# Kernel tuning notes

Measured on AMD Instinct MI355X. Metric: run time of the kernel, lower is better.

The kernel has to match this reference:

```python
"""Two-layer conditioned hybrid decoder trunk.

Layer 0 (even): adaLN-modulated RMSNorm, then ONE combined input projection
whose columns are split between a short gated convolution mixer (A, 8 channel
groups of 64) and an HGRN2 gated linear recurrence with state expansion
(B, 4 heads, 128x128 state per head, chunkwise form). The two outputs are
concatenated and sent through ONE output projection, followed by a gated
residual add and an adaLN-modulated squared-ReLU MLP.
Layer 1 (odd): adaLN-modulated RMSNorm, gMLP-style chunked spatial gating
(C, 4 head groups, 128x128 causal position-mixing matrix per group), gated
residual add, squared-ReLU MLP. A final RMSNorm closes the trunk.

Inputs: x (BATCH, SEQ, D_MODEL) float32, c (BATCH, D_MODEL) float32, params.
Output: (BATCH, SEQ, D_MODEL).
"""
import jax, jax.numpy as jnp
from jax import lax
import numpy as np

D_MODEL = 1024
BATCH = 8
SEQ = 4096
DEPTH = 2

N_EVEN = (DEPTH + 1) // 2
N_ODD = DEPTH // 2
EPS = 1e-6
A_WIDTH = D_MODEL // 2
CONV_WIDTH = 3
B_WIDTH = D_MODEL // 2
HG_HEADS = 4
HG_DK = B_WIDTH // HG_HEADS
HG_DV = B_WIDTH // HG_HEADS
HG_CHUNK = 64
IN0_SIZES = (A_WIDTH, A_WIDTH, A_WIDTH, B_WIDTH, B_WIDTH, B_WIDTH, B_WIDTH)
IN0_COLS = sum(IN0_SIZES)
IN0_SPLITS = tuple(int(s) for s in np.cumsum(IN0_SIZES)[:-1])
GM_WIDTH = D_MODEL
GM_GROUPS = 4
GM_CHUNK = 128
D_FF = 4 * D_MODEL


def rmsnorm(x, g):
    xf = x.astype(jnp.float32)
    inv = lax.rsqrt(jnp.mean(xf * xf, axis=-1, keepdims=True) + EPS)
    return (xf * inv).astype(x.dtype) * g


def layernorm(x, g, b):
    xf = x.astype(jnp.float32)
    mu = jnp.mean(xf, axis=-1, keepdims=True)
    xc = xf - mu
    inv = lax.rsqrt(jnp.mean(xc * xc, axis=-1, keepdims=True) + EPS)
    return (xc * inv).astype(x.dtype) * g + b


def ada_modulation(c, w, b):
    m = jnp.einsum('bd,de->be', jax.nn.silu(c), w) + b
    return jnp.split(m[:, None, :], 6, axis=-1)


def short_conv_mixer(gate_b, gate_c, h, w_conv, b_conv):
    z = gate_c * h
    s = z.shape[1]
    zp = jnp.pad(z, ((0, 0), (CONV_WIDTH - 1, 0), (0, 0)))
    conv = b_conv
    for tap in range(CONV_WIDTH):
        conv = conv + zp[:, tap:tap + s, :] * w_conv[tap]
    return gate_b * conv


def hgrn2_mixer(q, f_logit, i, g, lower_bound, gain):
    f32 = jnp.float32
    bsz, s, _ = q.shape
    n_chunks = s // HG_CHUNK
    lb = lower_bound.astype(f32)
    f = lb + (1.0 - lb) * jax.nn.sigmoid(f_logit.astype(f32))
    log_f = jnp.log(f)
    k = 1.0 - f

    def to_chunks(t, d):
        return t.reshape(bsz, n_chunks, HG_CHUNK, HG_HEADS, d).transpose(1, 0, 3, 2, 4)

    qc = to_chunks(q.astype(f32), HG_DK)
    kc = to_chunks(k, HG_DK)
    lfc = to_chunks(log_f, HG_DK)
    vc = to_chunks(i.astype(f32), HG_DV)
    causal = jnp.tril(jnp.ones((HG_CHUNK, HG_CHUNK), dtype=bool))[:, :, None]

    def step(state, inp):
        qb, kb, lfb, vb = inp
        cum = jnp.cumsum(lfb, axis=2)
        o_inter = jnp.einsum('bhck,bhkv->bhcv', qb * jnp.exp(cum), state)
        diff = cum[:, :, :, None, :] - cum[:, :, None, :, :]
        decay = jnp.exp(jnp.where(causal, diff, -jnp.inf))
        scores = jnp.einsum('bhtk,bhtsk,bhsk->bhts', qb, decay, kb)
        o_intra = jnp.einsum('bhts,bhsv->bhtv', scores, vb)
        last = cum[:, :, -1:, :]
        k_dec = kb * jnp.exp(last - cum)
        new_state = (jnp.exp(last[:, :, 0, :])[..., None] * state
                     + jnp.einsum('bhck,bhcv->bhkv', k_dec, vb))
        return new_state, o_inter + o_intra

    s0 = jnp.zeros((bsz, HG_HEADS, HG_DK, HG_DV), f32)
    _, o = lax.scan(step, s0, (qc, kc, lfc, vc))
    o = o.transpose(1, 0, 3, 2, 4).reshape(bsz, s, HG_HEADS, HG_DV)
    o = o * lax.rsqrt(jnp.mean(o * o, axis=-1, keepdims=True) + EPS)
    o = o.reshape(bsz, s, HG_HEADS * HG_DV) * gain.astype(f32) * jax.nn.silu(g.astype(f32))
    return o.astype(q.dtype)


def spatial_gating_mixer(z, ln_g, ln_b, w_s, b_s):
    u, v = jnp.split(z, 2, axis=-1)
    v = layernorm(v, ln_g, ln_b)
    bsz, s, e = v.shape
    vc = v.reshape(bsz, s // GM_CHUNK, GM_CHUNK, GM_GROUPS, e // GM_GROUPS)
    mask = jnp.tril(jnp.ones((GM_CHUNK, GM_CHUNK), dtype=w_s.dtype))
    w = w_s * mask
    mixed = jnp.einsum('gts,bnsgd->bntgd', w, vc) + b_s.T[None, None, :, :, None]
    return u * mixed.reshape(bsz, s, e)


def setup_inputs(seed: int = 0) -> dict:
    key = jax.random.key(seed)
    ks = jax.random.split(key, 24)
    nrm = jax.random.normal
    D = D_MODEL
    inp = {}
    inp["x"] = nrm(ks[0], (BATCH, SEQ, D), jnp.float32)
    inp["c"] = nrm(ks[1], (BATCH, D), jnp.float32)
    inp["ada_w"] = nrm(ks[2], (DEPTH, D, 6 * D), jnp.float32) * D ** -0.5
    inp["ada_b"] = nrm(ks[3], (DEPTH, 6 * D), jnp.float32) * 0.02
    inp["norm_mix_g"] = 1.0 + 0.02 * nrm(ks[4], (DEPTH, D), jnp.float32)
    inp["norm_ffn_g"] = 1.0 + 0.02 * nrm(ks[5], (DEPTH, D), jnp.float32)
    inp["w_in0"] = nrm(ks[6], (N_EVEN, D, IN0_COLS), jnp.float32) * D ** -0.5
    inp["conv_w"] = nrm(ks[7], (N_EVEN, CONV_WIDTH, A_WIDTH), jnp.float32) * CONV_WIDTH ** -0.5
    inp["conv_b"] = 0.02 * nrm(ks[8], (N_EVEN, A_WIDTH), jnp.float32)
    inp["hg_lb"] = 0.5 * nrm(ks[9], (DEPTH + 1, B_WIDTH), jnp.float32)
    inp["hg_gain"] = 1.0 + 0.02 * nrm(ks[10], (N_EVEN, B_WIDTH), jnp.float32)
    inp["w_out0"] = nrm(ks[11], (N_EVEN, A_WIDTH + B_WIDTH, D), jnp.float32) * (A_WIDTH + B_WIDTH) ** -0.5
    inp["w_in1"] = nrm(ks[12], (N_ODD, D, 2 * GM_WIDTH), jnp.float32) * D ** -0.5
    inp["b_in1"] = 0.02 * nrm(ks[13], (N_ODD, 2 * GM_WIDTH), jnp.float32)
    inp["gm_ln_g"] = 1.0 + 0.02 * nrm(ks[14], (N_ODD, GM_WIDTH), jnp.float32)
    inp["gm_ln_b"] = 0.02 * nrm(ks[15], (N_ODD, GM_WIDTH), jnp.float32)
    inp["gm_ws"] = nrm(ks[16], (N_ODD, GM_GROUPS, GM_CHUNK, GM_CHUNK), jnp.float32) * GM_CHUNK ** -0.5
    inp["gm_bs"] = 1.0 + 0.02 * nrm(ks[17], (N_ODD, GM_GROUPS, GM_CHUNK), jnp.float32)
    inp["w_out1"] = nrm(ks[18], (N_ODD, GM_WIDTH, D), jnp.float32) * GM_WIDTH ** -0.5
    inp["w_ff1"] = nrm(ks[19], (DEPTH, D, D_FF), jnp.float32) * D ** -0.5
    inp["w_ff2"] = nrm(ks[20], (DEPTH, D_FF, D), jnp.float32) * D_FF ** -0.5
    inp["final_g"] = 1.0 + 0.02 * nrm(ks[21], (D,), jnp.float32)
    return inp


def reference(x, c, ada_w, ada_b, norm_mix_g, norm_ffn_g, w_in0, conv_w, conv_b,
              hg_lb, hg_gain, w_out0, w_in1, b_in1, gm_ln_g, gm_ln_b, gm_ws, gm_bs,
              w_out1, w_ff1, w_ff2, final_g):
    lower_bounds = jnp.cumsum(jax.nn.softmax(hg_lb.astype(jnp.float32), axis=0), axis=0)
    for layer in range(DEPTH):
        sh1, sc1, g1, sh2, sc2, g2 = ada_modulation(c, ada_w[layer], ada_b[layer])
        h = rmsnorm(x, norm_mix_g[layer]) * (1.0 + sc1) + sh1
        j = layer // 2
        if layer % 2 == 0:
            p = jnp.einsum('bsd,de->bse', h, w_in0[j])
            a_b, a_c, a_h, b_q, b_f, b_i, b_g = jnp.split(p, IN0_SPLITS, axis=-1)
            y_a = short_conv_mixer(a_b, a_c, a_h, conv_w[j], conv_b[j])
            y_b = hgrn2_mixer(b_q, b_f, b_i, b_g, lower_bounds[layer], hg_gain[j])
            y = jnp.einsum('bse,ed->bsd', jnp.concatenate([y_a, y_b], axis=-1), w_out0[j])
        else:
            z = jax.nn.gelu(jnp.einsum('bsd,de->bse', h, w_in1[j]) + b_in1[j])
            y = spatial_gating_mixer(z, gm_ln_g[j], gm_ln_b[j], gm_ws[j], gm_bs[j])
            y = jnp.einsum('bse,ed->bsd', y, w_out1[j])
        x = x + g1 * y
        h = rmsnorm(x, norm_ffn_g[layer]) * (1.0 + sc2) + sh2
        hid = jnp.square(jax.nn.relu(jnp.einsum('bsd,df->bsf', h, w_ff1[layer])))
        x = x + g2 * jnp.einsum('bsf,fd->bsd', hid, w_ff2[layer])
    return rmsnorm(x, final_g)
```

## Files before the change

kernel.hip:

```cpp
#include <hip/hip_runtime.h>
#include <hip/hip_cooperative_groups.h>
#include <cstdio>
#include <cstdint>
namespace cg = cooperative_groups;
namespace pg8 {
#define PG8_LAS __attribute__((address_space(3)))
typedef unsigned short bf16_t;
typedef short bf16x8 __attribute__((ext_vector_type(8)));
typedef float f32x4 __attribute__((ext_vector_type(4)));
typedef unsigned u32x4 __attribute__((ext_vector_type(4)));
constexpr int BM = 256, BK = 64, HALF = 128, HTB = HALF * BK * 2  , STAGE_BYTES = 8 * HTB, NXCD = 8, WGM = 8;

__host__ __device__ __forceinline__ int lds_byte(int r, int c) { const int st = (r >> 4) * 2 + (c >> 5), rr = r & 15, cc = c & 31, ob = rr * 64 + cc * 2; return st * 1024 + (ob ^ (((ob >> 9) & 1) << 5)); }
__host__ __device__ __forceinline__ void stage_rc(int b, int& R, int& C) { const int st = b / 1024, sb = b % 1024, swz = sb ^ (((sb >> 9) & 1) << 5); R = (st >> 1) * 16 + swz / 64; C = (st & 1) * 32 + (swz % 64) / 2; }
__host__ __device__ __forceinline__ int perm32(int rho) { const int n = rho >> 4, i = rho & 15; return 8 * (i >> 2) + 4 * n + (i & 3); }

struct Unit { int pm, pn; };
struct Gemm { const bf16_t* A; const bf16_t* Bt; int M, N, K; };

struct StaticOrder {
    int nM, nN, nwg, G, c;
    __host__ __device__ void init(int M, int N, int G_, int c_) { nM = M / BM; nN = N / BM; nwg = nM * nN; G = G_; c = c_; }
    __host__ __device__ bool next(int i, Unit& u) const {
        const long L = (long)i * G + c; if (L >= nwg) return false;
        int wgid = (int)L; { const int q = nwg / NXCD, r = nwg % NXCD, xcd = wgid % NXCD, off = wgid / NXCD; wgid = (xcd < r ? xcd * (q + 1) : r * (q + 1) + (xcd - r) * q) + off; }
        const int nig = WGM * nN, gid = wgid / nig, fm = gid * WGM, gsz = (nM - fm) < WGM ? (nM - fm) : WGM;
        u.pm = fm + ((wgid % nig) % gsz); u.pn = (wgid % nig) / gsz; return true;
    }
    __device__ __forceinline__ void a_ready(const Unit&) const {}
    __device__ __forceinline__ void done(const Unit&) const {}
};

typedef float f32x2c_t __attribute__((ext_vector_type(2)));
typedef __bf16 bf16x2c_t __attribute__((ext_vector_type(2)));
__device__ __forceinline__ unsigned cvt_pk_bf16(float lo, float hi) { const f32x2c_t v = {lo, hi}; const bf16x2c_t b = __builtin_convertvector(v, bf16x2c_t); return __builtin_bit_cast(unsigned, b); }
typedef float f32x2 __attribute__((ext_vector_type(2)));
__device__ __forceinline__ float gelu_tanh(float x) {
    const float u = 0.7978845608f * (x + 0.044715f * x * x * x);
    const float e = __builtin_amdgcn_exp2f(-2.0f * 1.4426950408889634f * u);
    return x * __builtin_amdgcn_rcpf(1.0f + e);
}
template <int ACT> struct EpiBf16 {
    static constexpr bool PERM = true, AFTER_DRAIN = false;
    bf16_t* O; int ldc; const float* bias;
    __device__ __forceinline__ void operator()(const f32x4 (&acc)[2][2][4][2], const Unit& u, int wr, int wc, int fr, int fq) const {
        const int row0 = u.pm * BM + wr * 64 + fr; const int col0 = u.pn * BM + wc * 32 + 8 * fq;
        f32x4 bv[2][2];
#pragma unroll
        for (int bj = 0; bj < 2; ++bj)
#pragma unroll
            for (int n = 0; n < 2; ++n) bv[bj][n] = bias ? *(const f32x4*)(bias + col0 + bj * HALF + 4 * n) : (f32x4){0.f, 0.f, 0.f, 0.f};
#pragma unroll
        for (int ai = 0; ai < 2; ++ai)
#pragma unroll
            for (int m = 0; m < 4; ++m) { bf16_t* rowp = O + (size_t)(row0 + ai * HALF + m * 16) * ldc + col0;
#pragma unroll
                for (int bj = 0; bj < 2; ++bj) { f32x4 v0 = acc[ai][bj][m][0] + bv[bj][0], v1 = acc[ai][bj][m][1] + bv[bj][1];
                    if (ACT == 1) {
#pragma unroll
                        for (int i = 0; i < 4; ++i) { v0[i] = gelu_tanh(v0[i]); v1[i] = gelu_tanh(v1[i]); } }
                    if (ACT == 2) {
#pragma unroll
                        for (int i = 0; i < 4; ++i) { const float a = fmaxf(v0[i], 0.f), b = fmaxf(v1[i], 0.f); v0[i] = a * a; v1[i] = b * b; } }
                    u32x4 w; w.x = cvt_pk_bf16(v0[0], v0[1]); w.y = cvt_pk_bf16(v0[2], v0[3]); w.z = cvt_pk_bf16(v1[0], v1[1]); w.w = cvt_pk_bf16(v1[2], v1[3]);
                    *(u32x4*)(rowp + bj * HALF) = w; } }
    }
};
struct EpiResGate {
    static constexpr bool PERM = false, AFTER_DRAIN = false;
    const float* base; float* out; const float* gate;
    __device__ __forceinline__ void operator()(const f32x4 (&acc)[2][2][4][2], const Unit& u, int wr, int wc, int fr, int fq) const {
        const int row0 = u.pm * BM + wr * 64 + fr; const int col0 = u.pn * BM + wc * 32 + 4 * fq; const int b = u.pm >> 4;
        f32x4 gv[2][2];
#pragma unroll
        for (int bj = 0; bj < 2; ++bj)
#pragma unroll
            for (int n = 0; n < 2; ++n) gv[bj][n] = *(const f32x4*)(gate + (size_t)b * 6144 + col0 + bj * HALF + n * 16);
#pragma unroll
        for (int ai = 0; ai < 2; ++ai) {
            f32x4 bs[4][2][2];
#pragma unroll
            for (int m = 0; m < 4; ++m) { const size_t off = (size_t)(row0 + ai * HALF + m * 16) * 1024 + col0;
#pragma unroll
                for (int bj = 0; bj < 2; ++bj)
#pragma unroll
                    for (int n = 0; n < 2; ++n) bs[m][bj][n] = *(const f32x4*)(base + off + bj * HALF + n * 16); }
#pragma unroll
            for (int m = 0; m < 4; ++m) { const size_t off = (size_t)(row0 + ai * HALF + m * 16) * 1024 + col0;
#pragma unroll
                for (int bj = 0; bj < 2; ++bj)
#pragma unroll
                    for (int n = 0; n < 2; ++n) *(f32x4*)(out + off + bj * HALF + n * 16) = bs[m][bj][n] + gv[bj][n] * acc[ai][bj][m][n]; }
            asm volatile("" ::: "memory"); }
    }
};
template <bool BASE_F32> struct EpiResGateBf {
    static constexpr bool PERM = true, AFTER_DRAIN = false;
    const void* base; bf16_t* out; const float* gate;
    __device__ __forceinline__ void operator()(const f32x4 (&acc)[2][2][4][2], const Unit& u, int wr, int wc, int fr, int fq) const {
        const int row0 = u.pm * BM + wr * 64 + fr; const int col0 = u.pn * BM + wc * 32 + 8 * fq; const int b = u.pm >> 4;
        f32x4 gv[2][2];
#pragma unroll
        for (int bj = 0; bj < 2; ++bj)
#pragma unroll
            for (int n = 0; n < 2; ++n) gv[bj][n] = *(const f32x4*)(gate + (size_t)b * 6144 + col0 + bj * HALF + 4 * n);
#pragma unroll
        for (int ai = 0; ai < 2; ++ai) {
            f32x4 bs[4][2][2];
#pragma unroll
            for (int m = 0; m < 4; ++m) { const size_t off = (size_t)(row0 + ai * HALF + m * 16) * 1024 + col0;
#pragma unroll
                for (int bj = 0; bj < 2; ++bj) {
                    if (BASE_F32) { bs[m][bj][0] = *(const f32x4*)((const float*)base + off + bj * HALF); bs[m][bj][1] = *(const f32x4*)((const float*)base + off + bj * HALF + 4); }
                    else { const u32x4 w = *(const u32x4*)((const bf16_t*)base + off + bj * HALF);
                        bs[m][bj][0] = (f32x4){__builtin_bit_cast(float, w.x << 16), __builtin_bit_cast(float, w.x & 0xffff0000u), __builtin_bit_cast(float, w.y << 16), __builtin_bit_cast(float, w.y & 0xffff0000u)};
                        bs[m][bj][1] = (f32x4){__builtin_bit_cast(float, w.z << 16), __builtin_bit_cast(float, w.z & 0xffff0000u), __builtin_bit_cast(float, w.w << 16), __builtin_bit_cast(float, w.w & 0xffff0000u)}; } } }
#pragma unroll
            for (int m = 0; m < 4; ++m) { const size_t off = (size_t)(row0 + ai * HALF + m * 16) * 1024 + col0;
#pragma unroll
                for (int bj = 0; bj < 2; ++bj) { const f32x4 v0 = bs[m][bj][0] + gv[bj][0] * acc[ai][bj][m][0], v1 = bs[m][bj][1] + gv[bj][1] * acc[ai][bj][m][1];
                    u32x4 w; w.x = cvt_pk_bf16(v0[0], v0[1]); w.y = cvt_pk_bf16(v0[2], v0[3]); w.z = cvt_pk_bf16(v1[0], v1[1]); w.w = cvt_pk_bf16(v1[2], v1[3]);
                    *(u32x4*)(out + off + bj * HALF) = w; } }
            asm volatile("" ::: "memory"); }
    }
};
template <class Epi, class Sched, bool ALIGN_EPI = false, bool SP2 = false>
__device__ __forceinline__ void gemm_phase(PG8_LAS unsigned char* lds, const Gemm g, const Sched& S, const Epi& E) {
    const int tid = threadIdx.x, wid = __builtin_amdgcn_readfirstlane(tid >> 6), lane = tid & 63, wr = wid >> 2, wc = wid & 3, fr = lane & 15, fq = lane >> 4;
    const int K = g.K, nt = K / BK;
    unsigned voffA[2], voffB[2];
#pragma unroll
    for (int i = 0; i < 2; ++i) { int R, C; stage_rc(tid * 16 + i * 8192, R, C); const int Rb = Epi::PERM ? ((R & ~31) + perm32(R & 31)) : R;
        voffA[i] = (unsigned)(R * K + C) * 2u; voffB[i] = (unsigned)(Rb * K + C) * 2u; }
    const size_t kstep = (size_t)(BK * 2);
    const size_t hstep = (size_t)HALF * K * 2;
    const size_t tstep = 2 * hstep;
    const unsigned ldsw = (unsigned)wid * 1024u;
    const int aoff = lds_byte(wr * 64 + fr, fq * 8), boff = lds_byte(wc * 32 + fr, fq * 8);
#define PG8_SA(b, h) (((b) * 2 + (h)) * HTB)
#define PG8_SB(b, h) ((4 + (b) * 2 + (h)) * HTB)
#define PG8_STAGE(bufoff, gbase, voff) do { _Pragma("unroll") for (int _i = 0; _i < 2; ++_i) \
        __builtin_amdgcn_global_load_lds((const unsigned*)((const char*)(gbase) + (voff)[_i]), (PG8_LAS unsigned*)(lds + (bufoff) + ldsw + _i * 8192), 16, 0, 0); } while (0)
#define PG8_LDA(dst, b, h) do { _Pragma("unroll") for (int m = 0; m < 4; ++m) _Pragma("unroll") for (int k = 0; k < 2; ++k) dst[m][k] = *(const PG8_LAS bf16x8*)(lds + PG8_SA(b, h) + aoff + m * 2048 + k * 1024); } while (0)
#define PG8_LDB(dst, b, h) do { _Pragma("unroll") for (int n = 0; n < 2; ++n) _Pragma("unroll") for (int k = 0; k < 2; ++k) dst[n][k] = *(const PG8_LAS bf16x8*)(lds + PG8_SB(b, h) + boff + n * 2048 + k * 1024); } while (0)
#define PG8_MMA(ai, bj, At, Bt) do { __builtin_amdgcn_s_setprio(1); _Pragma("unroll") for (int m = 0; m < 4; ++m) _Pragma("unroll") for (int n = 0; n < 2; ++n) _Pragma("unroll") for (int k = 0; k < 2; ++k) \
        acc[ai][bj][m][n] = __builtin_amdgcn_mfma_f32_16x16x32_bf16(Bt[n][k], At[m][k], acc[ai][bj][m][n], 0, 0, 0); __builtin_amdgcn_s_setprio(0); } while (0)
#define PG8_WAIT_V(n) asm volatile("s_waitcnt vmcnt(" #n ")" ::: "memory")
#define PG8_WAIT_L(n) asm volatile("s_waitcnt lgkmcnt(" #n ")" ::: "memory")
#define PG8_BAR __builtin_amdgcn_s_barrier()
#define PG8_SCHED __builtin_amdgcn_sched_barrier(0)
    Unit cur, nxt; int ui = 0;
    if (!S.next(0, cur)) return;
    f32x4 acc[2][2][4][2];
#pragma unroll
    for (int a = 0; a < 2; ++a)
#pragma unroll
        for (int b = 0; b < 2; ++b)
#pragma unroll
            for (int m = 0; m < 4; ++m)
#pragma unroll
                for (int n = 0; n < 2; ++n) acc[a][b][m][n] = (f32x4){0.f, 0.f, 0.f, 0.f};
    bf16x8 At[4][2], B0[2][2], B1[2][2];
    const char* cA = (const char*)g.A + (size_t)cur.pm * tstep; const char* cB = (const char*)g.Bt + (size_t)cur.pn * tstep;
    S.a_ready(cur);
    if constexpr (SP2) {
        PG8_STAGE(PG8_SB(0, 0), cB, voffB); PG8_STAGE(PG8_SB(0, 1), cB + hstep, voffB); PG8_STAGE(PG8_SA(0, 0), cA, voffA); PG8_STAGE(PG8_SA(0, 1), cA + hstep, voffA);
        if (wr == 1) PG8_BAR;
        PG8_WAIT_V(2); PG8_BAR;
        PG8_STAGE(PG8_SB(1, 0), cB + kstep, voffB); PG8_STAGE(PG8_SA(1, 0), cA + kstep, voffA); PG8_STAGE(PG8_SB(1, 1), cB + hstep + kstep, voffB);
        PG8_WAIT_V(6); PG8_BAR;
    } else {
        PG8_STAGE(PG8_SB(0, 0), cB, voffB); PG8_STAGE(PG8_SA(0, 0), cA, voffA); PG8_STAGE(PG8_SB(0, 1), cB + hstep, voffB); PG8_STAGE(PG8_SA(0, 1), cA + hstep, voffA);
        if (wr == 1) PG8_BAR;
        PG8_WAIT_V(4); PG8_BAR;
        PG8_STAGE(PG8_SB(1, 0), cB + kstep, voffB); PG8_STAGE(PG8_SA(1, 0), cA + kstep, voffA); PG8_STAGE(PG8_SB(1, 1), cB + hstep + kstep, voffB);
        PG8_WAIT_V(6); PG8_BAR;
    }
    for (;;) {
        const bool has_next = S.next(ui + 1, nxt);
        const char* nA = has_next ? (const char*)g.A + (size_t)nxt.pm * tstep : cA; const char* nB = has_next ? (const char*)g.Bt + (size_t)nxt.pn * tstep : cB;
        for (int t = 0; t < nt; t += 2) {
            const bool last = (t == nt - 2);
            const char* a1 = cA + (size_t)(t + 1) * kstep;
            const char* a2 = last ? nA : cA + (size_t)(t + 2) * kstep; const char* b2 = last ? nB : cB + (size_t)(t + 2) * kstep;
            const char* a3 = a2 + kstep; const char* b3 = b2 + kstep;
            if (last && has_next) S.a_ready(nxt);
            if constexpr (SP2) {
            PG8_LDB(B0, 0, 0); PG8_LDB(B1, 0, 1); PG8_SCHED; PG8_LDA(At, 0, 0); PG8_STAGE(PG8_SA(1, 1), a1 + hstep, voffA);
            PG8_WAIT_V(8); PG8_WAIT_L(0); PG8_BAR; PG8_MMA(0, 0, At, B0); PG8_MMA(0, 1, At, B1); PG8_BAR; PG8_SCHED;
            PG8_LDA(At, 0, 1); PG8_STAGE(PG8_SB(0, 0), b2, voffB); PG8_STAGE(PG8_SB(0, 1), b2 + hstep, voffB); PG8_STAGE(PG8_SA(0, 0), a2, voffA);
            PG8_WAIT_V(8); PG8_WAIT_L(0); PG8_BAR; PG8_MMA(1, 0, At, B0); PG8_MMA(1, 1, At, B1); PG8_BAR; PG8_SCHED;
            PG8_LDB(B0, 1, 0); PG8_LDB(B1, 1, 1); PG8_SCHED; PG8_LDA(At, 1, 0); PG8_STAGE(PG8_SA(0, 1), a2 + hstep, voffA);
            PG8_WAIT_V(8); PG8_WAIT_L(0); PG8_BAR; PG8_MMA(0, 0, At, B0); PG8_MMA(0, 1, At, B1); PG8_BAR; PG8_SCHED;
            PG8_LDA(At, 1, 1); PG8_STAGE(PG8_SB(1, 0), b3, voffB); PG8_STAGE(PG8_SB(1, 1), b3 + hstep, voffB); PG8_STAGE(PG8_SA(1, 0), a3, voffA);
            PG8_WAIT_V(8); PG8_WAIT_L(0); PG8_BAR; PG8_MMA(1, 0, At, B0); PG8_MMA(1, 1, At, B1); PG8_BAR; PG8_SCHED;
            } else {
            PG8_LDB(B0, 0, 0); PG8_SCHED; PG8_LDA(At, 0, 0); PG8_STAGE(PG8_SA(1, 1), a1 + hstep, voffA);
            PG8_WAIT_L(8); PG8_BAR; PG8_WAIT_L(0); PG8_MMA(0, 0, At, B0); PG8_BAR; PG8_SCHED;
            PG8_LDB(B1, 0, 1); PG8_STAGE(PG8_SB(0, 0), b2, voffB);
            PG8_BAR; PG8_WAIT_L(0); PG8_MMA(0, 1, At, B1); PG8_BAR;
            PG8_LDA(At, 0, 1); PG8_STAGE(PG8_SA(0, 0), a2, voffA);
            PG8_BAR; PG8_WAIT_L(0); PG8_MMA(1, 0, At, B0); PG8_BAR; PG8_SCHED;
            PG8_STAGE(PG8_SB(0, 1), b2 + hstep, voffB);
            PG8_WAIT_V(6); PG8_BAR; PG8_MMA(1, 1, At, B1); PG8_BAR;
            PG8_LDB(B0, 1, 0); PG8_SCHED; PG8_LDA(At, 1, 0); PG8_STAGE(PG8_SA(0, 1), a2 + hstep, voffA);
            PG8_WAIT_L(8); PG8_BAR; PG8_WAIT_L(0); PG8_MMA(0, 0, At, B0); PG8_BAR; PG8_SCHED;
            PG8_LDB(B1, 1, 1); PG8_STAGE(PG8_SB(1, 0), b3, voffB);
            PG8_BAR; PG8_WAIT_L(0); PG8_MMA(0, 1, At, B1); PG8_BAR;
            PG8_LDA(At, 1, 1); PG8_STAGE(PG8_SA(1, 0), a3, voffA);
            PG8_BAR; PG8_WAIT_L(0); PG8_MMA(1, 0, At, B0); PG8_BAR; PG8_SCHED;
            PG8_STAGE(PG8_SB(1, 1), b3 + hstep, voffB);
            PG8_WAIT_V(6); PG8_BAR; PG8_MMA(1, 1, At, B1); PG8_BAR;
            }
        }
        if constexpr (ALIGN_EPI) { if (wr == 0) PG8_BAR; }
        if constexpr (!Epi::AFTER_DRAIN) { E(acc, cur, wr, wc, fr, fq); S.done(cur); }
        if (!has_next) break;
#pragma unroll
        for (int a = 0; a < 2; ++a)
#pragma unroll
            for (int b = 0; b < 2; ++b)
#pragma unroll
                for (int m = 0; m < 4; ++m)
#pragma unroll
                    for (int n = 0; n < 2; ++n) acc[a][b][m][n] = (f32x4){0.f, 0.f, 0.f, 0.f};
        cur = nxt; cA = nA; cB = nB; ++ui;
        if constexpr (ALIGN_EPI) { if (wr == 1) PG8_BAR; }
    }
    PG8_WAIT_V(0);
    if constexpr (!ALIGN_EPI) { if (wr == 0) PG8_BAR; }
    PG8_BAR;
    if constexpr (Epi::AFTER_DRAIN) { E.fused(acc, cur, wr, wc, fr, fq, lds, wid, lane); S.done(cur); }
#undef PG8_SA
#undef PG8_SB
#undef PG8_STAGE
#undef PG8_LDA
#undef PG8_LDB
#undef PG8_MMA
#undef PG8_WAIT_V
#undef PG8_WAIT_L
#undef PG8_BAR
#undef PG8_SCHED
}
}
namespace mk {
#define LAS __attribute__((address_space(3)))
typedef unsigned short bf16;
typedef short bf16x8 __attribute__((ext_vector_type(8)));
typedef short s16x4 __attribute__((ext_vector_type(4)));
typedef float f32x4 __attribute__((ext_vector_type(4)));
typedef unsigned v4u __attribute__((ext_vector_type(4)));
typedef unsigned v2u __attribute__((ext_vector_type(2)));

constexpr int BATCH = 8, SEQ = 4096, D = 1024, M = BATCH * SEQ, FF = 4096, NIN0 = 3584, NIN1 = 2048;
constexpr int NT = 512;
constexpr float EPS = 1e-6f;
constexpr size_t MiB = 1u << 20;
constexpr size_t WS_MODP = 440 * MiB;
constexpr int NCH = 16;
constexpr size_t WS_MODF = 3 * MiB;
constexpr size_t WS_DEC = 4 * MiB;
constexpr size_t WS_BAR = 5 * MiB, BAR_ZERO_BYTES = 16384;
constexpr int MISC_OFF = 131072;
constexpr size_t WS_WIN0 = 8 * MiB, WS_WOUT0 = 15 * MiB, WS_WIN1 = 17 * MiB, WS_WOUT1 = 21 * MiB, WS_WFF1 = 23 * MiB, WS_WFF2 = 39 * MiB;
constexpr size_t WS_H = 56 * MiB;
constexpr size_t WS_P = 120 * MiB;
constexpr size_t WS_S = 376 * MiB;
constexpr size_t WS_XR = 376 * MiB;
constexpr size_t WS_END = 448 * MiB;
constexpr int LDS_BYTES = 147456;
constexpr int NPH = 18;

struct Args { const float* in[22]; float* out; unsigned char* ws; int ph_lo, ph_hi; };

__device__ __forceinline__ float bf2f(unsigned u) { return __builtin_bit_cast(float, u << 16); }
__device__ __forceinline__ float bflo(unsigned w) { return __builtin_bit_cast(float, w << 16); }
__device__ __forceinline__ float bfhi(unsigned w) { return __builtin_bit_cast(float, w & 0xffff0000u); }
typedef float f32x2_t __attribute__((ext_vector_type(2)));
typedef __bf16 bf16x2_t __attribute__((ext_vector_type(2)));
__device__ __forceinline__ unsigned pk2(float lo, float hi) { const f32x2_t v = {lo, hi}; const bf16x2_t b = __builtin_convertvector(v, bf16x2_t); return __builtin_bit_cast(unsigned, b); }
__device__ __forceinline__ unsigned short f2bf(float f) { return __builtin_bit_cast(unsigned short, (__bf16)f); }
__device__ __forceinline__ float wave_sum(float v) {
#pragma unroll
    for (int o = 1; o < 64; o <<= 1) v += __shfl_xor(v, o);
    return v;
}
__device__ __forceinline__ float sigmoidf_(float x) { return __builtin_amdgcn_rcpf(1.0f + __expf(-x)); }
__device__ __forceinline__ float siluf_(float x) { return x * sigmoidf_(x); }

__device__ __forceinline__ bf16x8 rowfrag(LAS const unsigned char* T, int pitchB, int r0, int k0, int fr, int fq) {
    return *(LAS const bf16x8*)(T + (r0 + fr) * pitchB + (k0 + 8 * fq) * 2);
}
typedef short v4i16_t __attribute__((ext_vector_type(4)));
__device__ __forceinline__ bf16x8 trfrag(LAS const unsigned char* T, int pitchB, int k0, int n0, int lane) {
    const int g = lane >> 4, q = (lane & 15) >> 2, pp = lane & 3;
    LAS const unsigned char* p0 = T + (k0 + 8 * g + q) * pitchB + (n0 + 4 * pp) * 2;
    const v4i16_t a = __builtin_amdgcn_ds_read_tr16_b64_v4i16((LAS v4i16_t*)p0);
    const v4i16_t b = __builtin_amdgcn_ds_read_tr16_b64_v4i16((LAS v4i16_t*)(p0 + 4 * pitchB));
    return (bf16x8){a.x, a.y, a.z, a.w, b.x, b.y, b.z, b.w};
}
#define MFMA16(a, b, c) __builtin_amdgcn_mfma_f32_16x16x32_bf16((a), (b), (c), 0, 0, 0)

#define XB_TMO      128
#define XB_XCNT(j)  (256  + 64 * (j))
#define XB_XSUB(j)  (1280 + 64 * (j))
#define XB_XGEN(j)  (2304 + 64 * (j))
#define XB_TOP      3328
#define XB_TOPGEN   3392
#define XCD_BAR_WORDS 3456
#define XB_SPIN_CAP (1u << 18)

__device__ __forceinline__ unsigned xb_ld(unsigned* p)              { return __hip_atomic_load(p, __ATOMIC_RELAXED, __HIP_MEMORY_SCOPE_AGENT); }
__device__ __forceinline__ unsigned xb_add(unsigned* p, unsigned v) { return __hip_atomic_fetch_add(p, v, __ATOMIC_RELAXED, __HIP_MEMORY_SCOPE_AGENT); }
__device__ __forceinline__ unsigned xb_xcc_id() { return (unsigned)__builtin_amdgcn_s_getreg((3 << 11) | 20) & 0xFu; }
#define XB_SPIN(cond, bar) do { unsigned _sp = 0; while (cond) { __builtin_amdgcn_s_sleep(1); \
    if ((++_sp & 255u) == 0u) { if (xb_ld(&(bar)[XB_TMO])) break; if (_sp > XB_SPIN_CAP) { atomicAdd(&(bar)[XB_TMO], 1u); break; } } } } while (0)

struct XcdBarrier {
    unsigned* bar; unsigned x;
    volatile LAS unsigned* st;
};

__device__ __forceinline__ XcdBarrier xcd_barrier_post(unsigned* bar, volatile LAS unsigned* st) {
    XcdBarrier b; b.bar = bar; b.x = xb_xcc_id(); b.st = st;
    if (threadIdx.x == 0) (void)xb_add(&bar[XB_XCNT(b.x)], 1u);
    return b;
}
__device__ __forceinline__ void xcd_barrier_complete(unsigned* bar, unsigned x, unsigned& nloc, unsigned& nx) {
    const unsigned G = gridDim.x * gridDim.y * gridDim.z;
    unsigned sum, cnt, mine, sp = 0u;
    for (;;) {
        sum = 0u; cnt = 0u; mine = 0u;
#pragma unroll
        for (unsigned j = 0; j < 16; ++j) { const unsigned c = xb_ld(&bar[XB_XCNT(j)]); sum += c; cnt += (c > 0u) ? 1u : 0u; mine = (j == x) ? c : mine; }
        if (sum == G) break;
        __builtin_amdgcn_s_sleep(1);
        if ((++sp & 255u) == 0u) { if (xb_ld(&bar[XB_TMO])) break; if (sp > XB_SPIN_CAP) { atomicAdd(&bar[XB_TMO], 1u); break; } }
    }
    nloc = mine > 0u ? mine : 1u; nx = cnt > 0u ? cnt : 1u;
}

__device__ __forceinline__ void xcd_barrier(const XcdBarrier& b) {
    asm volatile("s_waitcnt vmcnt(0)" ::: "memory");
    __syncthreads();
    if (threadIdx.x == 0) {
        unsigned* bar = b.bar;
        __builtin_amdgcn_s_waitcnt(0);
        unsigned nloc = b.st[0], nx = b.st[1];
        if (nloc == 0u) { xcd_barrier_complete(bar, b.x, nloc, nx); b.st[0] = nloc; b.st[1] = nx; }
        const unsigned old = xb_add(&bar[XB_XSUB(b.x)], 1u);
        const unsigned gen = old / nloc;
        if (old + 1u == (gen + 1u) * nloc) {
            __builtin_amdgcn_fence(__ATOMIC_RELEASE, "agent");
            asm volatile("s_waitcnt vmcnt(0)" ::: "memory");
            const unsigned og = xb_add(&bar[XB_TOP], 1u);
            const unsigned tg = og / nx;
            if (og + 1u == (tg + 1u) * nx) xb_add(&bar[XB_TOPGEN], 1u);
            else XB_SPIN(xb_ld(&bar[XB_TOPGEN]) == tg, bar);
            __builtin_amdgcn_fence(__ATOMIC_ACQUIRE, "agent");
            xb_add(&bar[XB_XGEN(b.x)], 1u);
            asm volatile("s_waitcnt vmcnt(0)" ::: "memory");
        } else {
            XB_SPIN(xb_ld(&bar[XB_XGEN(b.x)]) == gen, bar);
            __builtin_amdgcn_fence(__ATOMIC_ACQUIRE, "agent");
            asm volatile("s_waitcnt vmcnt(0)" ::: "memory");
        }
    }
    __syncthreads();
}

__device__ __forceinline__ void transpose_item(const float* W, int K, int N, bf16* WT, LAS float* scr, int item, int lane) {
    const int nblk = N / 32, kb = item / nblk, nb = item % nblk, k0 = 64 * kb, n0 = 32 * nb;
    float tv[32];
#pragma unroll
    for (int i = 0; i < 32; ++i) tv[i] = W[(size_t)(k0 + 2 * i + (lane >> 5)) * N + n0 + (lane & 31)];
#pragma unroll
    for (int i = 0; i < 32; ++i) scr[(2 * i + (lane >> 5)) * 33 + (lane & 31)] = tv[i];
    asm volatile("s_waitcnt lgkmcnt(0)" ::: "memory");
    const int c = lane & 7;
#pragma unroll
    for (int j = 0; j < 4; ++j) { const int n = (lane >> 3) + 8 * j; const LAS float* s = scr + (8 * c) * 33 + n;
        v4u o; o.x = pk2(s[0 * 33], s[1 * 33]); o.y = pk2(s[2 * 33], s[3 * 33]); o.z = pk2(s[4 * 33], s[5 * 33]); o.w = pk2(s[6 * 33], s[7 * 33]);
        *(v4u*)(WT + (size_t)(n0 + n) * K + k0 + 8 * c) = o; }
    asm volatile("s_waitcnt lgkmcnt(0)" ::: "memory");
}
__device__ __forceinline__ void phase_prologue(const Args& a, LAS unsigned char* lds, int tid, int lane, int wave, int G) {
    LAS float* sc = (LAS float*)lds;
    const float* c = a.in[1];
    for (int i = tid; i < 8192; i += NT) sc[i] = siluf_(c[i]);
    __syncthreads();
    float* modp = (float*)(a.ws + WS_MODP);
    for (int it = blockIdx.x; it < 2 * NCH * 12; it += G) {
        const int l = it / (NCH * 12), r = it % (NCH * 12), ch = r / 12, eb = r % 12, e = eb * 512 + tid;
        const float* w = a.in[2] + ((size_t)l * 1024 + ch * 64) * 6144 + e;
        float acc0 = 0.f, acc1 = 0.f, acc2 = 0.f, acc3 = 0.f, acc4 = 0.f, acc5 = 0.f, acc6 = 0.f, acc7 = 0.f;
        const LAS float* s = sc + ch * 64;
#pragma unroll 16
        for (int d = 0; d < 64; ++d) { const float wv = w[(size_t)d * 6144];
            acc0 += s[d] * wv; acc1 += s[1024 + d] * wv; acc2 += s[2048 + d] * wv; acc3 += s[3072 + d] * wv;
            acc4 += s[4096 + d] * wv; acc5 += s[5120 + d] * wv; acc6 += s[6144 + d] * wv; acc7 += s[7168 + d] * wv; }
        float* o = modp + (size_t)((ch * 2 + l) * 8) * 6144 + e;
        o[0] = acc0; o[6144] = acc1; o[2 * 6144] = acc2; o[3 * 6144] = acc3; o[4 * 6144] = acc4; o[5 * 6144] = acc5; o[6 * 6144] = acc6; o[7 * 6144] = acc7;
    }
    __syncthreads();
    LAS float* scr = (LAS float*)(lds + 32768 + wave * 8704);
    const int gw = blockIdx.x * 8 + wave, NGW = G * 8;
    constexpr int I0 = 1792, I1 = 512, I2 = 1024, I3 = 512, I4 = 2048, I5 = 2048;
    constexpr int NITEMS = I0 + I1 + I2 + I3 + 2 * I4 + 2 * I5;
    for (int it = gw; it < NITEMS; it += NGW) {
        int r = it;
        if (r < I0) { transpose_item(a.in[6], 1024, NIN0, (bf16*)(a.ws + WS_WIN0), scr, r, lane); continue; } r -= I0;
        if (r < I1) { transpose_item(a.in[11], 1024, 1024, (bf16*)(a.ws + WS_WOUT0), scr, r, lane); continue; } r -= I1;
        if (r < I2) { transpose_item(a.in[12], 1024, NIN1, (bf16*)(a.ws + WS_WIN1), scr, r, lane); continue; } r -= I2;
        if (r < I3) { transpose_item(a.in[18], 1024, 1024, (bf16*)(a.ws + WS_WOUT1), scr, r, lane); continue; } r -= I3;
        if (r < 2 * I4) { const int l = r / I4; transpose_item(a.in[19] + (size_t)l * 1024 * 4096, 1024, 4096, (bf16*)(a.ws + WS_WFF1) + (size_t)l * 4096 * 1024, scr, r % I4, lane); continue; } r -= 2 * I4;
        { const int l = r / I5; transpose_item(a.in[20] + (size_t)l * 4096 * 1024, 4096, 1024, (bf16*)(a.ws + WS_WFF2) + (size_t)l * 1024 * 4096, scr, r % I5, lane); }
    }
}

template <bool PARTIAL>
__device__ __forceinline__ float modval(const Args& a, int l, int b, int idx) {
    if (PARTIAL) {
        const float* modp = (const float*)(a.ws + WS_MODP);
        float s = a.in[3][l * 6144 + idx];
#pragma unroll
        for (int ch = 0; ch < NCH; ++ch) s += modp[(size_t)((ch * 2 + l) * 8 + b) * 6144 + idx];
        return s;
    } else {
        return ((const float*)(a.ws + WS_MODF))[(size_t)(l * 8 + b) * 6144 + idx];
    }
}
template <bool PARTIAL>
__device__ __forceinline__ void phase_norm(const Args& a, LAS unsigned char* lds, const float* xsrc, const float* gvec, int l, int jshift, int jscale, int tid, int lane, int wave, int G) {
    bf16* h = (bf16*)(a.ws + WS_H);
    if (PARTIAL) {
        float* modf = (float*)(a.ws + WS_MODF);
        for (int i = blockIdx.x * NT + tid; i < 2 * 8 * 6144; i += G * NT) { const int ll = i / 49152, bb = (i / 6144) % 8, idx = i % 6144; modf[i] = modval<true>(a, ll, bb, idx); }
    }
    for (int blk = blockIdx.x; blk < 256; blk += G) {
        const int b = blk >> 5;
        f32x4 gs[4], sh[4];
        if (PARTIAL) {
            LAS float* mv = (LAS float*)lds;
            __syncthreads();
#pragma unroll
            for (int i = 0; i < 4; ++i) { const int e = tid + NT * i; mv[e] = modval<true>(a, l, b, (e < 1024 ? jscale * 1024 + e : jshift * 1024 + e - 1024)); }
            __syncthreads();
#pragma unroll
            for (int j = 0; j < 4; ++j) { const int col = lane * 4 + 256 * j;
#pragma unroll
                for (int i = 0; i < 4; ++i) { gs[j][i] = gvec[col + i] * (1.0f + mv[col + i]); sh[j][i] = mv[1024 + col + i]; } }
        } else {
#pragma unroll
        for (int j = 0; j < 4; ++j) { const int col = lane * 4 + 256 * j;
#pragma unroll
            for (int i = 0; i < 4; ++i) { gs[j][i] = gvec[col + i] * (1.0f + modval<PARTIAL>(a, l, b, jscale * 1024 + col + i)); sh[j][i] = modval<PARTIAL>(a, l, b, jshift * 1024 + col + i); } }
        }
        const float* xb = xsrc + (size_t)blk * 128 * 1024;
        f32x4 nx[4];
#pragma unroll
        for (int j = 0; j < 4; ++j) nx[j] = ((const f32x4*)(xb + (size_t)wave * 1024) + lane)[64 * j];
        for (int r = wave; r < 128; r += 8) {
            const size_t m = (size_t)blk * 128 + r;
            f32x4 v[4]; float ss = 0.f;
#pragma unroll
            for (int j = 0; j < 4; ++j) { v[j] = nx[j]; ss += (v[j].x * v[j].x + v[j].y * v[j].y) + (v[j].z * v[j].z + v[j].w * v[j].w); }
            if (r + 8 < 128) {
#pragma unroll
                for (int j = 0; j < 4; ++j) nx[j] = ((const f32x4*)(xb + (size_t)(r + 8) * 1024) + lane)[64 * j];
            }
            const float inv = 1.0f / sqrtf(wave_sum(ss) * (1.0f / 1024.0f) + EPS);
            v2u* o8 = (v2u*)(h + m * 1024) + lane;
#pragma unroll
            for (int j = 0; j < 4; ++j) { const f32x4 o = v[j] * inv * gs[j] + sh[j]; v2u w; w.x = pk2(o.x, o.y); w.y = pk2(o.z, o.w); o8[64 * j] = w; }
        }
    }
}
__device__ __forceinline__ void unpack8(const v4u w, float (&x)[16], int o) {
#pragma unroll
    for (int i = 0; i < 4; ++i) { x[o + 2 * i] = bflo(w[i]); x[o + 2 * i + 1] = bfhi(w[i]); }
}
__device__ __forceinline__ void phase_norm_bf(const Args& a, const float* gvec, int l, int jshift, int jscale, int tid, int lane, int wave, int G) {
    bf16* h = (bf16*)(a.ws + WS_H); const bf16* xr = (const bf16*)(a.ws + WS_XR);
    for (int blk = blockIdx.x; blk < 256; blk += G) {
        const int b = blk >> 5;
        float gs[16], sh[16];
#pragma unroll
        for (int j = 0; j < 2; ++j)
#pragma unroll
            for (int i = 0; i < 8; ++i) { const int col = lane * 8 + 512 * j + i; gs[8 * j + i] = gvec[col] * (1.0f + modval<false>(a, l, b, jscale * 1024 + col)); sh[8 * j + i] = modval<false>(a, l, b, jshift * 1024 + col); }
        const bf16* xb = xr + (size_t)blk * 128 * 1024 + lane * 8;
        v4u n0 = *(const v4u*)(xb + (size_t)wave * 1024), n1 = *(const v4u*)(xb + (size_t)wave * 1024 + 512);
        for (int r = wave; r < 128; r += 8) {
            float x[16]; unpack8(n0, x, 0); unpack8(n1, x, 8);
            if (r + 8 < 128) { n0 = *(const v4u*)(xb + (size_t)(r + 8) * 1024); n1 = *(const v4u*)(xb + (size_t)(r + 8) * 1024 + 512); }
            float ss = 0.f;
#pragma unroll
            for (int i = 0; i < 16; ++i) ss += x[i] * x[i];
            const float inv = 1.0f / sqrtf(wave_sum(ss) * (1.0f / 1024.0f) + EPS);
            bf16* ho = h + ((size_t)blk * 128 + r) * 1024 + lane * 8;
#pragma unroll
            for (int j = 0; j < 2; ++j) { v4u w;
#pragma unroll
                for (int i = 0; i < 4; ++i) w[i] = pk2(x[8 * j + 2 * i] * inv * gs[8 * j + 2 * i] + sh[8 * j + 2 * i], x[8 * j + 2 * i + 1] * inv * gs[8 * j + 2 * i + 1] + sh[8 * j + 2 * i + 1]);
                *(v4u*)(ho + 512 * j) = w; }
        }
    }
}
__device__ __forceinline__ void phase_final_norm(const Args& a, int lane, int wave, int G) {
    const float* g = a.in[21]; const bf16* xr = (const bf16*)(a.ws + WS_XR);
    float gs[16];
#pragma unroll
    for (int j = 0; j < 2; ++j)
#pragma unroll
        for (int i = 0; i < 8; ++i) gs[8 * j + i] = g[lane * 8 + 512 * j + i];
    int m = blockIdx.x * 8 + wave;
    v4u n0 = (v4u){0u, 0u, 0u, 0u}, n1 = n0;
    if (m < M) { n0 = *(const v4u*)(xr + (size_t)m * 1024 + lane * 8); n1 = *(const v4u*)(xr + (size_t)m * 1024 + lane * 8 + 512); }
    for (; m < M; m += G * 8) {
        float x[16]; unpack8(n0, x, 0); unpack8(n1, x, 8);
        if (m + G * 8 < M) { n0 = *(const v4u*)(xr + (size_t)(m + G * 8) * 1024 + lane * 8); n1 = *(const v4u*)(xr + (size_t)(m + G * 8) * 1024 + lane * 8 + 512); }
        float ss = 0.f;
#pragma unroll
        for (int i = 0; i < 16; ++i) ss += x[i] * x[i];
        const float inv = 1.0f / sqrtf(wave_sum(ss) * (1.0f / 1024.0f) + EPS);
        float* o = a.out + (size_t)m * 1024 + lane * 8;
#pragma unroll
        for (int j = 0; j < 2; ++j) {
            *(f32x4*)(o + 512 * j) = (f32x4){x[8 * j] * inv * gs[8 * j], x[8 * j + 1] * inv * gs[8 * j + 1], x[8 * j + 2] * inv * gs[8 * j + 2], x[8 * j + 3] * inv * gs[8 * j + 3]};
            *(f32x4*)(o + 512 * j + 4) = (f32x4){x[8 * j + 4] * inv * gs[8 * j + 4], x[8 * j + 5] * inv * gs[8 * j + 5], x[8 * j + 6] * inv * gs[8 * j + 6], x[8 * j + 7] * inv * gs[8 * j + 7]};
        }
    }
}

__device__ __forceinline__ void conv_mixer(const Args& a, int tid, int G) {
    const bf16* p = (const bf16*)(a.ws + WS_P); bf16* y = (bf16*)(a.ws + WS_H);
    const float* cw = a.in[7]; const float* cb = a.in[8];
    constexpr int TSEG = 16;
    for (int it = blockIdx.x * NT + tid; it < (M / TSEG) * 64; it += G * NT) {
        const int c0 = (it & 63) * 8, mbase = (it >> 6) * TSEG, t0 = mbase & (SEQ - 1);
        float w0[8], w1[8], w2[8], bb[8], z1[8], z2[8];
#pragma unroll
        for (int i = 0; i < 8; ++i) { w0[i] = cw[c0 + i]; w1[i] = cw[512 + c0 + i]; w2[i] = cw[1024 + c0 + i]; bb[i] = cb[c0 + i]; z1[i] = 0.f; z2[i] = 0.f; }
        const bf16* pr = p + (size_t)mbase * NIN0 + c0;
        if (t0 >= 2) {
            const v4u c1 = *(const v4u*)(pr - (size_t)NIN0 + 512), h1 = *(const v4u*)(pr - (size_t)NIN0 + 1024), c2 = *(const v4u*)(pr - (size_t)2 * NIN0 + 512), h2 = *(const v4u*)(pr - (size_t)2 * NIN0 + 1024);
#pragma unroll
            for (int i = 0; i < 4; ++i) { z1[2 * i] = bflo(c1[i]) * bflo(h1[i]); z1[2 * i + 1] = bfhi(c1[i]) * bfhi(h1[i]); z2[2 * i] = bflo(c2[i]) * bflo(h2[i]); z2[2 * i + 1] = bfhi(c2[i]) * bfhi(h2[i]); }
        }
#pragma unroll 4
        for (int j = 0; j < TSEG; ++j) {
            const v4u cc = *(const v4u*)(pr + (size_t)j * NIN0 + 512), hh = *(const v4u*)(pr + (size_t)j * NIN0 + 1024), gb = *(const v4u*)(pr + (size_t)j * NIN0);
            float z0[8], o[8];
#pragma unroll
            for (int i = 0; i < 4; ++i) { z0[2 * i] = bflo(cc[i]) * bflo(hh[i]); z0[2 * i + 1] = bfhi(cc[i]) * bfhi(hh[i]); }
#pragma unroll
            for (int i = 0; i < 8; ++i) o[i] = bb[i] + w0[i] * z2[i] + w1[i] * z1[i] + w2[i] * z0[i];
            v4u w;
#pragma unroll
            for (int i = 0; i < 4; ++i) w[i] = pk2(bflo(gb[i]) * o[2 * i], bfhi(gb[i]) * o[2 * i + 1]);
            *(v4u*)(y + (size_t)(mbase + j) * 1024 + c0) = w;
#pragma unroll
            for (int i = 0; i < 8; ++i) { z2[i] = z1[i]; z1[i] = z0[i]; }
        }
    }
}
constexpr int HP = 272;
constexpr int HG_SEG = 0, HG_QD = 2048, HG_QR = 19456, HG_KR = 36864, HG_V = 54272, HG_S = 71680, HG_P = 106496, HG_O = 19456;
constexpr int PP = 144;
constexpr int OP = 528;
__device__ __forceinline__ void hg_cum(LAS unsigned char* lds, int tid, const unsigned short (&fraw)[16], const float (&lbl)[3], float (&cum)[16], float (&kk)[16], float& mid, float& last) {
    const int k = tid & 127, seg = tid >> 7;
    const float mx = fmaxf(lbl[0], fmaxf(lbl[1], lbl[2]));
    const float e0 = __expf(lbl[0] - mx), e1 = __expf(lbl[1] - mx), e2 = __expf(lbl[2] - mx), lb = e0 / (e0 + e1 + e2);
    float run = 0.f;
#pragma unroll
    for (int i = 0; i < 16; ++i) { const float x = bf2f(fraw[i]); const float f = lb + (1.0f - lb) * sigmoidf_(x); run += __logf(f); cum[i] = run; kk[i] = 1.0f - f; }
    LAS float* st = (LAS float*)(lds + HG_SEG);
    st[seg * 128 + k] = run;
    __syncthreads();
    const float s0 = st[k], s1 = st[128 + k], s2 = st[256 + k], s3 = st[384 + k];
    const float off = seg == 0 ? 0.f : (seg == 1 ? s0 : (seg == 2 ? s0 + s1 : s0 + s1 + s2));
    mid = s0 + s1; last = (s0 + s1) + (s2 + s3);
#pragma unroll
    for (int i = 0; i < 16; ++i) cum[i] += off;
}
__device__ __forceinline__ void hg_ld_col(unsigned short (&r)[16], const bf16* p, int m0, int col, int tid) {
    const bf16* q = p + (size_t)(m0 + (tid >> 7) * 16) * NIN0 + col + (tid & 127);
#pragma unroll
    for (int i = 0; i < 16; ++i) r[i] = q[(size_t)i * NIN0];
}
__device__ __forceinline__ void hg_ld_lb(float (&l)[3], const float* lbp, int h, int tid) { const int ch = h * 128 + (tid & 127); l[0] = lbp[ch]; l[1] = lbp[512 + ch]; l[2] = lbp[1024 + ch]; }
__device__ __forceinline__ void load_tile128(LAS unsigned char* dst, const bf16* src, size_t src_pitch, int rows, int tid) {
    for (int id = tid; id < rows * 16; id += NT) { const int r = id >> 4, c = id & 15; *(LAS v4u*)(dst + r * HP + c * 16) = *(const v4u*)(src + (size_t)r * src_pitch + c * 8); }
}
template <int N16> __device__ __forceinline__ void tile_ld(v4u (&t)[N16], const bf16* src, size_t src_pitch, int tid) {
#pragma unroll
    for (int i = 0; i < N16; ++i) { const int id = tid + NT * i, r = id >> 4, c = id & 15; t[i] = *(const v4u*)(src + (size_t)r * src_pitch + c * 8); }
}
template <int N16> __device__ __forceinline__ void tile_st(const v4u (&t)[N16], LAS unsigned char* dst, int tid) {
#pragma unroll
    for (int i = 0; i < N16; ++i) { const int id = tid + NT * i, r = id >> 4, c = id & 15; *(LAS v4u*)(dst + r * HP + c * 16) = t[i]; }
}
__device__ __forceinline__ void hg_pass_a(const Args& a, LAS unsigned char* lds, int tid, int lane, int wave, int G) {
    const bf16* p = (const bf16*)(a.ws + WS_P);
    bf16* loc = (bf16*)a.out; float* dec = (float*)(a.ws + WS_DEC);
    unsigned short fraw[16]; float lbl[3]; v4u vt[2];
    if ((int)blockIdx.x < 2048) { const int u0 = blockIdx.x, h0 = (u0 >> 6) & 3, mm = (u0 >> 8) * SEQ + (u0 & 63) * 64;
        hg_ld_col(fraw, p, mm, 2048 + h0 * 128, tid); hg_ld_lb(lbl, a.in[9], h0, tid); tile_ld<2>(vt, p + (size_t)mm * NIN0 + 2560 + h0 * 128, NIN0, tid); }
    for (int unit = blockIdx.x; unit < 2048; unit += G) {
        unsigned short nfraw[16]; float nlbl[3]; v4u nvt[2];
        const int nu = unit + G;
        if (nu < 2048) { const int h1 = (nu >> 6) & 3, mm = (nu >> 8) * SEQ + (nu & 63) * 64;
            hg_ld_col(nfraw, p, mm, 2048 + h1 * 128, tid); hg_ld_lb(nlbl, a.in[9], h1, tid); tile_ld<2>(nvt, p + (size_t)mm * NIN0 + 2560 + h1 * 128, NIN0, tid); }
        float cum[16], kk[16], mid, last;
        hg_cum(lds, tid, fraw, lbl, cum, kk, mid, last);
        const int k = tid & 127, seg = tid >> 7;
#pragma unroll
        for (int i = 0; i < 16; ++i) *(LAS unsigned short*)(lds + HG_KR + (seg * 16 + i) * HP + k * 2) = f2bf(kk[i] * __expf(last - cum[i]));
        if (seg == 0) dec[unit * 128 + k] = __expf(last);
        tile_st<2>(vt, lds + HG_V, tid);
        if (nu < 2048) {
#pragma unroll
            for (int i = 0; i < 16; ++i) fraw[i] = nfraw[i];
            lbl[0] = nlbl[0]; lbl[1] = nlbl[1]; lbl[2] = nlbl[2]; vt[0] = nvt[0]; vt[1] = nvt[1]; }
        __syncthreads();
        f32x4 acc[8];
#pragma unroll
        for (int n = 0; n < 8; ++n) acc[n] = (f32x4){0.f, 0.f, 0.f, 0.f};
#pragma unroll
        for (int ks = 0; ks < 2; ++ks) {
            const bf16x8 B = trfrag(lds + HG_KR, HP, 32 * ks, 16 * wave, lane);
#pragma unroll
            for (int n = 0; n < 8; ++n) { const bf16x8 A = trfrag(lds + HG_V, HP, 32 * ks, 16 * n, lane); acc[n] = MFMA16(A, B, acc[n]); }
        }
        const int fr = lane & 15, fq = lane >> 4;
        bf16* lo = loc + (size_t)unit * 16384 + (16 * wave + fr) * 128 + 4 * fq;
#pragma unroll
        for (int n = 0; n < 8; ++n) { v2u w; w.x = pk2(acc[n][0], acc[n][1]); w.y = pk2(acc[n][2], acc[n][3]); *(v2u*)(lo + 16 * n) = w; }
        __syncthreads();
    }
}
__device__ __forceinline__ void hg_pass_b(const Args& a, int tid, int G) {
    const bf16* loc = (const bf16*)a.out; const float* dec = (const float*)(a.ws + WS_DEC); bf16* st = (bf16*)(a.ws + WS_S);
    for (int idx = blockIdx.x * NT + tid; idx < 32 * 128 * 32; idx += G * NT) {
        const int bh = idx >> 12, k = (idx >> 5) & 127, v4 = idx & 31;
        f32x4 S = (f32x4){0.f, 0.f, 0.f, 0.f};
        const size_t e0 = (size_t)bh * 64 * 16384 + k * 128 + v4 * 4;
#pragma unroll 16
        for (int c = 0; c < 64; ++c) {
            const v2u Lw = *(const v2u*)(loc + e0 + (size_t)c * 16384); const float d = dec[(bh * 64 + c) * 128 + k];
            const f32x4 L = (f32x4){bflo(Lw.x), bfhi(Lw.x), bflo(Lw.y), bfhi(Lw.y)};
            v2u w; w.x = pk2(S.x, S.y); w.y = pk2(S.z, S.w);
            *(v2u*)(st + e0 + (size_t)c * 16384) = w;
            S = S * d + L;
        }
    }
}
__device__ __forceinline__ void hg_pass_c(const Args& a, LAS unsigned char* lds, int tid, int lane, int wave, int G) {
    const bf16* p = (const bf16*)(a.ws + WS_P); const bf16* stg = (const bf16*)(a.ws + WS_S); bf16* y = (bf16*)(a.ws + WS_H);
    const float* gain = a.in[10];
    const int fr = lane & 15, fq = lane >> 4;
    unsigned short fraw[16], qraw[16]; float lbl[3]; v4u vt[2], stt4[4], graw[2];
#define HG_LOAD_C(U, F, Q, L, V, S, GR) do { const int h_ = ((U) >> 6) & 3, mm_ = ((U) >> 8) * SEQ + ((U) & 63) * 64; \
        hg_ld_col(F, p, mm_, 2048 + h_ * 128, tid); hg_ld_col(Q, p, mm_, 1536 + h_ * 128, tid); hg_ld_lb(L, a.in[9], h_, tid); \
        tile_ld<2>(V, p + (size_t)mm_ * NIN0 + 2560 + h_ * 128, NIN0, tid); tile_ld<4>(S, stg + (size_t)(U) * 16384, 128, tid); \
        { const bf16* gp_ = p + (size_t)(mm_ + (tid >> 3)) * NIN0 + 3072 + h_ * 128 + (tid & 7) * 16; GR[0] = *(const v4u*)gp_; GR[1] = *(const v4u*)(gp_ + 8); } } while (0)
    if ((int)blockIdx.x < 2048) HG_LOAD_C((int)blockIdx.x, fraw, qraw, lbl, vt, stt4, graw);
    for (int unit = blockIdx.x; unit < 2048; unit += G) {
        const int b = unit >> 8, h = (unit >> 6) & 3, c = unit & 63, m0 = b * SEQ + c * 64;
        unsigned short nfraw[16], nqraw[16]; float nlbl[3]; v4u nvt[2], nstt4[4], ngraw[2];
        const int nu = unit + G;
        if (nu < 2048) HG_LOAD_C(nu, nfraw, nqraw, nlbl, nvt, nstt4, ngraw);
        const v4u g0 = graw[0], g1 = graw[1];
        {
            const int k = tid & 127, seg = tid >> 7;
            float cum[16], kk[16], mid, last;
            hg_cum(lds, tid, fraw, lbl, cum, kk, mid, last);
#pragma unroll
            for (int i = 0; i < 16; ++i) {
                const float q = bf2f(qraw[i]);
                const int o = (seg * 16 + i) * HP + k * 2;
                *(LAS unsigned short*)(lds + HG_QD + o) = f2bf(q * __expf(cum[i]));
                *(LAS unsigned short*)(lds + HG_QR + o) = f2bf(q * __expf(fminf(cum[i] - mid, 80.f)));
                *(LAS unsigned short*)(lds + HG_KR + o) = f2bf(kk[i] * __expf(fminf(mid - cum[i], 80.f)));
            }
        }
        tile_st<2>(vt, lds + HG_V, tid);
        tile_st<4>(stt4, lds + HG_S, tid);
        if (nu < 2048) {
#pragma unroll
            for (int i = 0; i < 16; ++i) { fraw[i] = nfraw[i]; qraw[i] = nqraw[i]; }
            lbl[0] = nlbl[0]; lbl[1] = nlbl[1]; lbl[2] = nlbl[2]; vt[0] = nvt[0]; vt[1] = nvt[1];
#pragma unroll
            for (int i = 0; i < 4; ++i) stt4[i] = nstt4[i];
            graw[0] = ngraw[0]; graw[1] = ngraw[1]; }
        __syncthreads();
        {
            const int tt = wave >> 1;
#pragma unroll
            for (int j = 0; j < 2; ++j) {
                const int stl = (wave & 1) * 2 + j;
                f32x4 sc = (f32x4){0.f, 0.f, 0.f, 0.f};
                if (stl <= tt) {
#pragma unroll
                    for (int ks = 0; ks < 4; ++ks) sc = MFMA16(rowfrag(lds + HG_QR, HP, 16 * tt, 32 * ks, fr, fq), rowfrag(lds + HG_KR, HP, 16 * stl, 32 * ks, fr, fq), sc);
                }
#pragma unroll
                for (int r = 0; r < 4; ++r) { const int t = 16 * tt + 4 * fq + r, s = 16 * stl + fr;
                    *(LAS unsigned short*)(lds + HG_P + t * PP + s * 2) = f2bf(s <= t ? sc[r] : 0.f); }
            }
        }
        __syncthreads();
        {
            const int tt = wave >> 1, n0 = (wave & 1) * 4;
            f32x4 acc[4];
#pragma unroll
            for (int n = 0; n < 4; ++n) acc[n] = (f32x4){0.f, 0.f, 0.f, 0.f};
#pragma unroll
            for (int ks = 0; ks < 4; ++ks) { const bf16x8 A = rowfrag(lds + HG_QD, HP, 16 * tt, 32 * ks, fr, fq);
#pragma unroll
                for (int n = 0; n < 4; ++n) acc[n] = MFMA16(A, trfrag(lds + HG_S, HP, 32 * ks, 16 * (n0 + n), lane), acc[n]); }
#pragma unroll
            for (int ks = 0; ks < 2; ++ks) { const bf16x8 A = rowfrag(lds + HG_P, PP, 16 * tt, 32 * ks, fr, fq);
#pragma unroll
                for (int n = 0; n < 4; ++n) acc[n] = MFMA16(A, trfrag(lds + HG_V, HP, 32 * ks, 16 * (n0 + n), lane), acc[n]); }
#pragma unroll
            for (int n = 0; n < 4; ++n)
#pragma unroll
                for (int r = 0; r < 4; ++r) *(LAS float*)(lds + HG_O + (16 * tt + 4 * fq + r) * OP + (16 * (n0 + n) + fr) * 4) = acc[n][r];
        }
        __syncthreads();
        {
            const int t = tid >> 3, part = tid & 7, v0 = part * 16;
            f32x4 o[4]; float ss = 0.f;
#pragma unroll
            for (int j = 0; j < 4; ++j) { o[j] = *(LAS const f32x4*)(lds + HG_O + t * OP + (v0 + 4 * j) * 4); ss += (o[j].x * o[j].x + o[j].y * o[j].y) + (o[j].z * o[j].z + o[j].w * o[j].w); }
            ss += __shfl_xor(ss, 1); ss += __shfl_xor(ss, 2); ss += __shfl_xor(ss, 4);
            const float inv = 1.0f / sqrtf(ss * (1.0f / 128.0f) + EPS);
            const float* gn = gain + h * 128 + v0;
            v4u w0, w1;
#pragma unroll
            for (int i = 0; i < 4; ++i) {
                const float ga = bflo(g0[i]), gb = bfhi(g0[i]), gc = bflo(g1[i]), gd = bfhi(g1[i]);
                const int e = 2 * i;
                const float oa = o[e >> 2][e & 3], ob = o[(e + 1) >> 2][(e + 1) & 3], oc = o[(8 + e) >> 2][(8 + e) & 3], od = o[(9 + e) >> 2][(9 + e) & 3];
                w0[i] = pk2(oa * inv * gn[e] * siluf_(ga), ob * inv * gn[e + 1] * siluf_(gb));
                w1[i] = pk2(oc * inv * gn[8 + e] * siluf_(gc), od * inv * gn[9 + e] * siluf_(gd));
            }
            bf16* yo = y + (size_t)(m0 + t) * 1024 + 512 + h * 128 + v0;
            *(v4u*)yo = w0; *(v4u*)(yo + 8) = w1;
        }
        __syncthreads();
    }
}

constexpr int SG_STAT = 0, SG_W = 1024, SG_V = 35840, SGVP = 528;
__device__ __forceinline__ void phase_sgu(const Args& a, LAS unsigned char* lds, int tid, int lane, int wave, int G) {
    const bf16* z = (const bf16*)(a.ws + WS_P); bf16* y = (bf16*)(a.ws + WS_H);
    const float* lng = a.in[14]; const float* lnb = a.in[15]; const float* ws = a.in[16]; const float* bs = a.in[17];
    const int fr = lane & 15, fq = lane >> 4;
    for (int unit = blockIdx.x; unit < 256; unit += G) {
        const int m0 = unit * 128;
        LAS float* stt = (LAS float*)(lds + SG_STAT);
        {
            const bf16* vb = z + (size_t)m0 * NIN1 + 1024 + lane * 8;
            v4u a0 = *(const v4u*)(vb + (size_t)wave * NIN1), a1 = *(const v4u*)(vb + (size_t)wave * NIN1 + 512);
            for (int r = wave; r < 128; r += 8) {
                float x[16]; unpack8(a0, x, 0); unpack8(a1, x, 8);
                if (r + 8 < 128) { a0 = *(const v4u*)(vb + (size_t)(r + 8) * NIN1); a1 = *(const v4u*)(vb + (size_t)(r + 8) * NIN1 + 512); }
                float s = 0.f, q = 0.f;
#pragma unroll
                for (int i = 0; i < 16; ++i) { s += x[i]; q += x[i] * x[i]; }
#pragma unroll
                for (int o = 1; o < 64; o <<= 1) { s += __shfl_xor(s, o); q += __shfl_xor(q, o); }
                const float mean = s * (1.0f / 1024.0f);
                const float var = fmaxf(q * (1.0f / 1024.0f) - mean * mean, 0.f);
                if (lane == 0) { stt[2 * r] = mean; stt[2 * r + 1] = 1.0f / sqrtf(var + EPS); }
            }
        }
        __syncthreads();
        for (int g = 0; g < 4; ++g) {
            {
                const int t = tid >> 2, s0 = (tid & 3) * 32;
                const float* wr = ws + (size_t)g * 16384 + t * 128 + s0;
#pragma unroll
                for (int j = 0; j < 4; ++j) {
                    const f32x4 w0 = *(const f32x4*)(wr + 8 * j), w1 = *(const f32x4*)(wr + 8 * j + 4);
                    const int s = s0 + 8 * j;
                    v4u o;
                    o.x = pk2(s + 0 <= t ? w0.x : 0.f, s + 1 <= t ? w0.y : 0.f); o.y = pk2(s + 2 <= t ? w0.z : 0.f, s + 3 <= t ? w0.w : 0.f);
                    o.z = pk2(s + 4 <= t ? w1.x : 0.f, s + 5 <= t ? w1.y : 0.f); o.w = pk2(s + 6 <= t ? w1.z : 0.f, s + 7 <= t ? w1.w : 0.f);
                    *(LAS v4u*)(lds + SG_W + t * HP + s * 2) = o;
                }
            }
#pragma unroll 2
            for (int i = 0; i < 8; ++i) {
                const int id = tid + NT * i, s = id >> 5, dc = (id & 31) * 8, col = g * 256 + dc;
                const v4u vv = *(const v4u*)(z + (size_t)(m0 + s) * NIN1 + 1024 + col);
                const float mean = stt[2 * s], rstd = stt[2 * s + 1];
                const f32x4 g0 = *(const f32x4*)(lng + col), g1 = *(const f32x4*)(lng + col + 4), b0 = *(const f32x4*)(lnb + col), b1 = *(const f32x4*)(lnb + col + 4);
                v4u o;
                o.x = pk2((bflo(vv.x) - mean) * rstd * g0.x + b0.x, (bfhi(vv.x) - mean) * rstd * g0.y + b0.y);
                o.y = pk2((bflo(vv.y) - mean) * rstd * g0.z + b0.z, (bfhi(vv.y) - mean) * rstd * g0.w + b0.w);
                o.z = pk2((bflo(vv.z) - mean) * rstd * g1.x + b1.x, (bfhi(vv.z) - mean) * rstd * g1.y + b1.y);
                o.w = pk2((bflo(vv.w) - mean) * rstd * g1.z + b1.z, (bfhi(vv.w) - mean) * rstd * g1.w + b1.w);
                *(LAS v4u*)(lds + SG_V + s * SGVP + dc * 2) = o;
            }
            __syncthreads();
            f32x4 acc[16];
#pragma unroll
            for (int n = 0; n < 16; ++n) acc[n] = (f32x4){0.f, 0.f, 0.f, 0.f};
            for (int ks = 0; ks < 4; ++ks) {
                if (32 * ks > 16 * wave + 15) break;
                const bf16x8 A = rowfrag(lds + SG_W, HP, 16 * wave, 32 * ks, fr, fq);
#pragma unroll
                for (int n = 0; n < 16; ++n) acc[n] = MFMA16(A, trfrag(lds + SG_V, SGVP, 32 * ks, 16 * n, lane), acc[n]);
            }
            __syncthreads();
#pragma unroll
            for (int r = 0; r < 4; ++r) {
                const int t = 16 * wave + 4 * fq + r; const float bsv = bs[g * 128 + t];
#pragma unroll
                for (int n = 0; n < 16; ++n) *(LAS unsigned short*)(lds + SG_V + t * SGVP + (16 * n + fr) * 2) = f2bf(acc[n][r] + bsv);
            }
            __syncthreads();
#pragma unroll 4
            for (int i = 0; i < 8; ++i) {
                const int id = tid + NT * i, t = id >> 5, dc = (id & 31) * 8;
                const v4u mx = *(LAS const v4u*)(lds + SG_V + t * SGVP + dc * 2);
                const v4u uu = *(const v4u*)(z + (size_t)(m0 + t) * NIN1 + g * 256 + dc);
                v4u o;
#pragma unroll
                for (int j = 0; j < 4; ++j) o[j] = pk2(bflo(mx[j]) * bflo(uu[j]), bfhi(mx[j]) * bfhi(uu[j]));
                *(v4u*)(y + (size_t)(m0 + t) * 1024 + g * 256 + dc) = o;
            }
            __syncthreads();
        }
    }
}

#ifndef MK_N_LAUNCHES
#define MK_N_LAUNCHES 1
#endif

__global__ void __launch_bounds__(512, 2) fwd(Args a) {
    extern __shared__ __attribute__((aligned(16))) unsigned char lds_raw[];
    LAS unsigned char* lds = (LAS unsigned char*)lds_raw;
    cg::grid_group grid = cg::this_grid();
    volatile LAS unsigned* MISC = (volatile LAS unsigned*)(lds + MISC_OFF);
    if (threadIdx.x < 16) MISC[threadIdx.x] = 0u;
    __syncthreads();
    const XcdBarrier xbar = xcd_barrier_post((unsigned*)(a.ws + WS_BAR), MISC + 8);
    const int lo = a.ph_lo, hi = a.ph_hi;
#define IN(k) (lo <= (k) && (k) < hi)
#ifndef DBL_MASK
#define DBL_MASK 0
#endif
#define REP(k) _Pragma("unroll 1") for (int rep_ = 0; rep_ <= ((DBL_MASK >> (k)) & 1); ++rep_)
#define SEAM(k) do { if (IN(k) && IN((k) + 1)) { xcd_barrier(xbar); } } while (0)
#define PHASE_VARS int tid = threadIdx.x; asm volatile("" : "+v"(tid)); int G = gridDim.x; asm volatile("" : "+s"(G)); \
    const int lane = tid & 63, wave = __builtin_amdgcn_readfirstlane(tid >> 6); (void)lane; (void)wave; \
    bf16* const H = (bf16*)(a.ws + WS_H); bf16* const P = (bf16*)(a.ws + WS_P); const float* const modf = (const float*)(a.ws + WS_MODF); (void)H; (void)P; (void)modf;
#define GEMM_RES(ph, l, ffn) if (IN(ph)) REP(ph) { PHASE_VARS \
        const bf16* Bt = (ffn) ? (const bf16*)(a.ws + WS_WFF2) + (size_t)(l) * 1024 * 4096 : (const bf16*)(a.ws + ((l) ? WS_WOUT1 : WS_WOUT0)); \
        pg8::Gemm g{(ffn) ? P : H, Bt, M, 1024, (ffn) ? 4096 : 1024}; pg8::StaticOrder S; S.init(M, 1024, G, (int)blockIdx.x); \
        if ((ph) == 6) { pg8::EpiResGateBf<true> E{a.in[0], (bf16*)(a.ws + WS_XR), modf + (size_t)(l) * 8 * 6144 + ((ffn) ? 5 : 2) * 1024}; \
            pg8::gemm_phase<pg8::EpiResGateBf<true>, pg8::StaticOrder, false, true>(lds, g, S, E); } \
        else { pg8::EpiResGateBf<false> E{a.ws + WS_XR, (bf16*)(a.ws + WS_XR), modf + (size_t)(l) * 8 * 6144 + ((ffn) ? 5 : 2) * 1024}; \
            pg8::gemm_phase<pg8::EpiResGateBf<false>, pg8::StaticOrder, false, true>(lds, g, S, E); } } SEAM(ph);
#define GEMM_FF1(ph, l) if (IN(ph)) REP(ph) { PHASE_VARS \
        pg8::Gemm g{H, (const bf16*)(a.ws + WS_WFF1) + (size_t)(l) * 4096 * 1024, M, FF, 1024}; pg8::StaticOrder S; S.init(M, FF, G, (int)blockIdx.x); \
        pg8::EpiBf16<2> E{P, FF, nullptr}; \
        pg8::gemm_phase<pg8::EpiBf16<2>, pg8::StaticOrder, true, true>(lds, g, S, E); } SEAM(ph);
#define NORM(ph, l, ffn) if (IN(ph)) REP(ph) { PHASE_VARS \
        phase_norm_bf(a, ((ffn) ? a.in[5] : a.in[4]) + (l) * 1024, (l), (ffn) ? 3 : 0, (ffn) ? 4 : 1, tid, lane, wave, G); } SEAM(ph);

    if (a.ph_hi > NPH) grid.sync();
    if (IN(0)) REP(0) { PHASE_VARS phase_prologue(a, lds, tid, lane, wave, G); } SEAM(0);
    if (IN(1)) REP(1) { PHASE_VARS phase_norm<true>(a, lds, a.in[0], a.in[4], 0, 0, 1, tid, lane, wave, G); } SEAM(1);
    if (IN(2)) REP(2) { PHASE_VARS
        pg8::Gemm g{H, (const bf16*)(a.ws + WS_WIN0), M, NIN0, 1024}; pg8::StaticOrder S; S.init(M, NIN0, G, (int)blockIdx.x);
        pg8::EpiBf16<0> E{P, NIN0, nullptr};
        pg8::gemm_phase<pg8::EpiBf16<0>, pg8::StaticOrder, true, true>(lds, g, S, E); } SEAM(2);
    if (IN(3)) REP(3) { PHASE_VARS conv_mixer(a, tid, G); hg_pass_a(a, lds, tid, lane, wave, G); } SEAM(3);
    if (IN(4)) REP(4) { PHASE_VARS hg_pass_b(a, tid, G); } SEAM(4);
    if (IN(5)) REP(5) { PHASE_VARS hg_pass_c(a, lds, tid, lane, wave, G); } SEAM(5);
    GEMM_RES(6, 0, false)
    NORM(7, 0, true)
    GEMM_FF1(8, 0)
    GEMM_RES(9, 0, true)
    NORM(10, 1, false)
    if (IN(11)) REP(11) { PHASE_VARS
        pg8::Gemm g{H, (const bf16*)(a.ws + WS_WIN1), M, NIN1, 1024}; pg8::StaticOrder S; S.init(M, NIN1, G, (int)blockIdx.x);
        pg8::EpiBf16<1> E{P, NIN1, a.in[13]};
        pg8::gemm_phase<pg8::EpiBf16<1>, pg8::StaticOrder, true, true>(lds, g, S, E); } SEAM(11);
    if (IN(12)) REP(12) { PHASE_VARS phase_sgu(a, lds, tid, lane, wave, G); } SEAM(12);
    GEMM_RES(13, 1, false)
    NORM(14, 1, true)
    GEMM_FF1(15, 1)
    GEMM_RES(16, 1, true)
    if (IN(17)) REP(17) { PHASE_VARS phase_final_norm(a, lane, wave, G); }
}
}

extern "C" void kernel_launch(void* const* d_in, const int* in_sizes, int n_in, void* d_out, int out_size, void* d_ws, size_t ws_size, hipStream_t stream) {
    using namespace mk;
    static int grid = 0;
    if (grid == 0) {
        if (n_in != 22 || out_size != M * D || ws_size < WS_END) { fprintf(stderr, "kernel_launch: unexpected shapes (n_in %d out %d ws %zu)\n", n_in, out_size, ws_size); grid = -1; return; }
        int dev = 0, cus = 0, per_cu = 0;
        (void)hipGetDevice(&dev); (void)hipDeviceGetAttribute(&cus, hipDeviceAttributeMultiprocessorCount, dev);
        if (hipFuncSetAttribute((const void*)fwd, hipFuncAttributeMaxDynamicSharedMemorySize, LDS_BYTES) != hipSuccess) fprintf(stderr, "kernel_launch: hipFuncSetAttribute failed\n");
        if (hipOccupancyMaxActiveBlocksPerMultiprocessor(&per_cu, (const void*)fwd, NT, LDS_BYTES) != hipSuccess || per_cu < 1) { fprintf(stderr, "kernel_launch: occupancy query says %d\n", per_cu); per_cu = 1; }
        (void)hipGetLastError();
        grid = cus * per_cu;
        if (grid <= 0) grid = 256;
    }
    if (grid < 0) return;
    if (hipMemsetAsync((char*)d_ws + WS_BAR, 0, BAR_ZERO_BYTES, stream) != hipSuccess) fprintf(stderr, "kernel_launch: memset of barrier words failed\n");
    Args a{};
    for (int i = 0; i < 22; ++i) a.in[i] = (const float*)d_in[i];
    a.out = (float*)d_out; a.ws = (unsigned char*)d_ws;
#if MK_N_LAUNCHES == 1
    a.ph_lo = 0; a.ph_hi = NPH;
    void* args[] = {&a};
    hipError_t e = hipLaunchCooperativeKernel((const void*)fwd, dim3(grid), dim3(NT), args, LDS_BYTES, stream);
    if (e != hipSuccess) fprintf(stderr, "cooperative launch failed: %s (grid %d)\n", hipGetErrorString(e), grid);
#else
    for (int ph = 0; ph < NPH; ++ph) {
        a.ph_lo = ph; a.ph_hi = ph + 1;
        hipLaunchKernelGGL(fwd, dim3(grid), dim3(NT), LDS_BYTES, stream, a);
    }
#endif
}
```

Measured before the change: 1.876 ms.

## Partition work per XCD by batch and replace grid barriers with group barriers

Assigns each XCD-local group of workgroups whole batch elements across the norm, GEMM, conv, HGRN2 and SGU phases, and uses a new per-group barrier in place of the full-grid XCD barrier at most phase seams. Cross-batch seams (after the prologue and some norms) still use the global barrier. The aim is cheaper synchronisation and better L2 locality, since each batch's data stays on one XCD. The cost is possible load imbalance when the 8 batches do not divide evenly across groups. The spin loop also has an iteration cap that breaks out silently.

```diff
diff --git a/kernel.hip b/kernel.hip
--- a/kernel.hip
+++ b/kernel.hip
@@ -260,7 +260,7 @@
 constexpr int NCH = 16;
 constexpr size_t WS_MODF = 3 * MiB;
 constexpr size_t WS_DEC = 4 * MiB;
-constexpr size_t WS_BAR = 5 * MiB, BAR_ZERO_BYTES = 16384;
+constexpr size_t WS_BAR = 5 * MiB, BAR_ZERO_BYTES = 32768;
 constexpr int MISC_OFF = 131072;
 constexpr size_t WS_WIN0 = 8 * MiB, WS_WOUT0 = 15 * MiB, WS_WIN1 = 17 * MiB, WS_WOUT1 = 21 * MiB, WS_WFF1 = 23 * MiB, WS_WFF2 = 39 * MiB;
 constexpr size_t WS_H = 56 * MiB;
@@ -369,6 +369,41 @@
     __syncthreads();
 }
 
+struct Grp { int NG, GS, grp, gi; };
+#define GB_RANK(j) (4096 + 64 * (j))
+#define GB_SUB(j)  (5120 + 64 * (j))
+#define GB_GEN(j)  (6144 + 64 * (j))
+__device__ __forceinline__ Grp make_grp(volatile LAS unsigned* MISC) {
+    Grp g; g.GS = __builtin_amdgcn_readfirstlane((int)MISC[8]); g.NG = __builtin_amdgcn_readfirstlane((int)MISC[9]);
+    g.grp = __builtin_amdgcn_readfirstlane((int)MISC[10]); g.gi = __builtin_amdgcn_readfirstlane((int)MISC[11]);
+    if (g.GS < 1) g.GS = 1; if (g.NG < 1) g.NG = 1;
+    return g; }
+__device__ __forceinline__ bool grp_item(const Grp& g, int L, int per_batch, int& b, int& j) { b = g.grp + (L / per_batch) * g.NG; j = L % per_batch; return b < 8; }
+__device__ __forceinline__ void grp_barrier(unsigned* bar, unsigned x, const Grp& g) {
+    asm volatile("s_waitcnt vmcnt(0)" ::: "memory");
+    __syncthreads();
+    if (threadIdx.x == 0) {
+        const unsigned nloc = (unsigned)g.GS;
+        const unsigned old = xb_add(&bar[GB_SUB(x)], 1u), gen = old / nloc;
+        if (old + 1u == (gen + 1u) * nloc) xb_add(&bar[GB_GEN(x)], 1u);
+        else { unsigned sp = 0u; while (xb_ld(&bar[GB_GEN(x)]) == gen) { __builtin_amdgcn_s_sleep(1); if (++sp > (1u << 22)) break; } }
+        __builtin_amdgcn_fence(__ATOMIC_ACQUIRE, "agent");
+        asm volatile("s_waitcnt vmcnt(0)" ::: "memory");
+    }
+    __syncthreads();
+}
+struct GroupOrder {
+    int nN, nU, NG, GS, grp, gi;
+    __device__ void init(int N, const Grp& g) { nN = N / 256; nU = 16 * nN; NG = g.NG; GS = g.GS; grp = g.grp; gi = g.gi; }
+    __device__ bool next(int i, pg8::Unit& u) const {
+        const int L = i * GS + gi, b = grp + (L / nU) * NG, w = L % nU; if (b >= 8) return false;
+        const int g2 = w / (8 * nN), r = w % (8 * nN);
+        u.pm = 16 * b + 8 * g2 + (r % 8); u.pn = r / 8; return true;
+    }
+    __device__ __forceinline__ void a_ready(const pg8::Unit&) const {}
+    __device__ __forceinline__ void done(const pg8::Unit&) const {}
+};
+
 __device__ __forceinline__ void transpose_item(const float* W, int K, int N, bf16* WT, LAS float* scr, int item, int lane) {
     const int nblk = N / 32, kb = item / nblk, nb = item % nblk, k0 = 64 * kb, n0 = 32 * nb;
     float tv[32];
@@ -431,14 +466,14 @@
     }
 }
 template <bool PARTIAL>
-__device__ __forceinline__ void phase_norm(const Args& a, LAS unsigned char* lds, const float* xsrc, const float* gvec, int l, int jshift, int jscale, int tid, int lane, int wave, int G) {
+__device__ __forceinline__ void phase_norm(const Args& a, LAS unsigned char* lds, const float* xsrc, const float* gvec, int l, int jshift, int jscale, int tid, int lane, int wave, const Grp& gr) {
     bf16* h = (bf16*)(a.ws + WS_H);
     if (PARTIAL) {
         float* modf = (float*)(a.ws + WS_MODF);
-        for (int i = blockIdx.x * NT + tid; i < 2 * 8 * 6144; i += G * NT) { const int ll = i / 49152, bb = (i / 6144) % 8, idx = i % 6144; modf[i] = modval<true>(a, ll, bb, idx); }
-    }
-    for (int blk = blockIdx.x; blk < 256; blk += G) {
-        const int b = blk >> 5;
+        for (int L = gr.gi * NT + tid;; L += gr.GS * NT) { int bb, i; if (!grp_item(gr, L, 2 * 6144, bb, i)) break; const int ll = i / 6144, idx = i % 6144; modf[(size_t)(ll * 8 + bb) * 6144 + idx] = modval<true>(a, ll, bb, idx); }
+    }
+    for (int L = gr.gi;; L += gr.GS) {
+        int b, j_; if (!grp_item(gr, L, 32, b, j_)) break; const int blk = b * 32 + j_;
         f32x4 gs[4], sh[4];
         if (PARTIAL) {
             LAS float* mv = (LAS float*)lds;
@@ -480,10 +515,10 @@
 #pragma unroll
     for (int i = 0; i < 4; ++i) { x[o + 2 * i] = bflo(w[i]); x[o + 2 * i + 1] = bfhi(w[i]); }
 }
-__device__ __forceinline__ void phase_norm_bf(const Args& a, const float* gvec, int l, int jshift, int jscale, int tid, int lane, int wave, int G) {
+__device__ __forceinline__ void phase_norm_bf(const Args& a, const float* gvec, int l, int jshift, int jscale, int tid, int lane, int wave, const Grp& gr) {
     bf16* h = (bf16*)(a.ws + WS_H); const bf16* xr = (const bf16*)(a.ws + WS_XR);
-    for (int blk = blockIdx.x; blk < 256; blk += G) {
-        const int b = blk >> 5;
+    for (int L = gr.gi;; L += gr.GS) {
+        int b, j_; if (!grp_item(gr, L, 32, b, j_)) break; const int blk = b * 32 + j_;
         float gs[16], sh[16];
 #pragma unroll
         for (int j = 0; j < 2; ++j)
@@ -507,38 +542,41 @@
         }
     }
 }
-__device__ __forceinline__ void phase_final_norm(const Args& a, int lane, int wave, int G) {
+__device__ __forceinline__ void phase_final_norm(const Args& a, int lane, int wave, const Grp& gr) {
     const float* g = a.in[21]; const bf16* xr = (const bf16*)(a.ws + WS_XR);
     float gs[16];
 #pragma unroll
     for (int j = 0; j < 2; ++j)
 #pragma unroll
         for (int i = 0; i < 8; ++i) gs[8 * j + i] = g[lane * 8 + 512 * j + i];
-    int m = blockIdx.x * 8 + wave;
-    v4u n0 = (v4u){0u, 0u, 0u, 0u}, n1 = n0;
-    if (m < M) { n0 = *(const v4u*)(xr + (size_t)m * 1024 + lane * 8); n1 = *(const v4u*)(xr + (size_t)m * 1024 + lane * 8 + 512); }
-    for (; m < M; m += G * 8) {
-        float x[16]; unpack8(n0, x, 0); unpack8(n1, x, 8);
-        if (m + G * 8 < M) { n0 = *(const v4u*)(xr + (size_t)(m + G * 8) * 1024 + lane * 8); n1 = *(const v4u*)(xr + (size_t)(m + G * 8) * 1024 + lane * 8 + 512); }
-        float ss = 0.f;
-#pragma unroll
-        for (int i = 0; i < 16; ++i) ss += x[i] * x[i];
-        const float inv = 1.0f / sqrtf(wave_sum(ss) * (1.0f / 1024.0f) + EPS);
-        float* o = a.out + (size_t)m * 1024 + lane * 8;
-#pragma unroll
-        for (int j = 0; j < 2; ++j) {
-            *(f32x4*)(o + 512 * j) = (f32x4){x[8 * j] * inv * gs[8 * j], x[8 * j + 1] * inv * gs[8 * j + 1], x[8 * j + 2] * inv * gs[8 * j + 2], x[8 * j + 3] * inv * gs[8 * j + 3]};
-            *(f32x4*)(o + 512 * j + 4) = (f32x4){x[8 * j + 4] * inv * gs[8 * j + 4], x[8 * j + 5] * inv * gs[8 * j + 5], x[8 * j + 6] * inv * gs[8 * j + 6], x[8 * j + 7] * inv * gs[8 * j + 7]};
-        }
-    }
-}
-
-__device__ __forceinline__ void conv_mixer(const Args& a, int tid, int G) {
+    for (int L = gr.gi;; L += gr.GS) {
+        int b, j_; if (!grp_item(gr, L, 32, b, j_)) break; const int blk = b * 32 + j_;
+        const bf16* xb = xr + (size_t)blk * 128 * 1024 + lane * 8;
+        v4u n0 = *(const v4u*)(xb + (size_t)wave * 1024), n1 = *(const v4u*)(xb + (size_t)wave * 1024 + 512);
+        for (int r = wave; r < 128; r += 8) {
+            float x[16]; unpack8(n0, x, 0); unpack8(n1, x, 8);
+            if (r + 8 < 128) { n0 = *(const v4u*)(xb + (size_t)(r + 8) * 1024); n1 = *(const v4u*)(xb + (size_t)(r + 8) * 1024 + 512); }
+            float ss = 0.f;
+#pragma unroll
+            for (int i = 0; i < 16; ++i) ss += x[i] * x[i];
+            const float inv = 1.0f / sqrtf(wave_sum(ss) * (1.0f / 1024.0f) + EPS);
+            float* o = a.out + ((size_t)blk * 128 + r) * 1024 + lane * 8;
+#pragma unroll
+            for (int j = 0; j < 2; ++j) {
+                *(f32x4*)(o + 512 * j) = (f32x4){x[8 * j] * inv * gs[8 * j], x[8 * j + 1] * inv * gs[8 * j + 1], x[8 * j + 2] * inv * gs[8 * j + 2], x[8 * j + 3] * inv * gs[8 * j + 3]};
+                *(f32x4*)(o + 512 * j + 4) = (f32x4){x[8 * j + 4] * inv * gs[8 * j + 4], x[8 * j + 5] * inv * gs[8 * j + 5], x[8 * j + 6] * inv * gs[8 * j + 6], x[8 * j + 7] * inv * gs[8 * j + 7]};
+            }
+        }
+    }
+}
+
+__device__ __forceinline__ void conv_mixer(const Args& a, int tid, const Grp& gr) {
     const bf16* p = (const bf16*)(a.ws + WS_P); bf16* y = (bf16*)(a.ws + WS_H);
     const float* cw = a.in[7]; const float* cb = a.in[8];
     constexpr int TSEG = 16;
-    for (int it = blockIdx.x * NT + tid; it < (M / TSEG) * 64; it += G * NT) {
-        const int c0 = (it & 63) * 8, mbase = (it >> 6) * TSEG, t0 = mbase & (SEQ - 1);
+    for (int L = gr.gi * NT + tid;; L += gr.GS * NT) {
+        int b_, it; if (!grp_item(gr, L, (SEQ / TSEG) * 64, b_, it)) break;
+        const int c0 = (it & 63) * 8, mbase = b_ * SEQ + (it >> 6) * TSEG, t0 = mbase & (SEQ - 1);
         float w0[8], w1[8], w2[8], bb[8], z1[8], z2[8];
 #pragma unroll
         for (int i = 0; i < 8; ++i) { w0[i] = cw[c0 + i]; w1[i] = cw[512 + c0 + i]; w2[i] = cw[1024 + c0 + i]; bb[i] = cb[c0 + i]; z1[i] = 0.f; z2[i] = 0.f; }
@@ -602,16 +640,18 @@
 #pragma unroll
     for (int i = 0; i < N16; ++i) { const int id = tid + NT * i, r = id >> 4, c = id & 15; *(LAS v4u*)(dst + r * HP + c * 16) = t[i]; }
 }
-__device__ __forceinline__ void hg_pass_a(const Args& a, LAS unsigned char* lds, int tid, int lane, int wave, int G) {
+__device__ __forceinline__ int hg_unit(const Grp& gr, int L) { int b, j; return grp_item(gr, L, 256, b, j) ? b * 256 + j : -1; }
+__device__ __forceinline__ void hg_pass_a(const Args& a, LAS unsigned char* lds, int tid, int lane, int wave, const Grp& gr) {
     const bf16* p = (const bf16*)(a.ws + WS_P);
     bf16* loc = (bf16*)a.out; float* dec = (float*)(a.ws + WS_DEC);
     unsigned short fraw[16]; float lbl[3]; v4u vt[2];
-    if ((int)blockIdx.x < 2048) { const int u0 = blockIdx.x, h0 = (u0 >> 6) & 3, mm = (u0 >> 8) * SEQ + (u0 & 63) * 64;
+    int Lc = gr.gi, unit = hg_unit(gr, Lc);
+    if (unit >= 0) { const int u0 = unit, h0 = (u0 >> 6) & 3, mm = (u0 >> 8) * SEQ + (u0 & 63) * 64;
         hg_ld_col(fraw, p, mm, 2048 + h0 * 128, tid); hg_ld_lb(lbl, a.in[9], h0, tid); tile_ld<2>(vt, p + (size_t)mm * NIN0 + 2560 + h0 * 128, NIN0, tid); }
-    for (int unit = blockIdx.x; unit < 2048; unit += G) {
+    while (unit >= 0) {
         unsigned short nfraw[16]; float nlbl[3]; v4u nvt[2];
-        const int nu = unit + G;
-        if (nu < 2048) { const int h1 = (nu >> 6) & 3, mm = (nu >> 8) * SEQ + (nu & 63) * 64;
+        Lc += gr.GS; const int nu = hg_unit(gr, Lc);
+        if (nu >= 0) { const int h1 = (nu >> 6) & 3, mm = (nu >> 8) * SEQ + (nu & 63) * 64;
             hg_ld_col(nfraw, p, mm, 2048 + h1 * 128, tid); hg_ld_lb(nlbl, a.in[9], h1, tid); tile_ld<2>(nvt, p + (size_t)mm * NIN0 + 2560 + h1 * 128, NIN0, tid); }
         float cum[16], kk[16], mid, last;
         hg_cum(lds, tid, fraw, lbl, cum, kk, mid, last);
@@ -620,7 +660,8 @@
         for (int i = 0; i < 16; ++i) *(LAS unsigned short*)(lds + HG_KR + (seg * 16 + i) * HP + k * 2) = f2bf(kk[i] * __expf(last - cum[i]));
         if (seg == 0) dec[unit * 128 + k] = __expf(last);
         tile_st<2>(vt, lds + HG_V, tid);
-        if (nu < 2048) {
+        const int unit_c = unit; unit = nu;
+        if (nu >= 0) {
 #pragma unroll
             for (int i = 0; i < 16; ++i) fraw[i] = nfraw[i];
             lbl[0] = nlbl[0]; lbl[1] = nlbl[1]; lbl[2] = nlbl[2]; vt[0] = nvt[0]; vt[1] = nvt[1]; }
@@ -635,15 +676,16 @@
             for (int n = 0; n < 8; ++n) { const bf16x8 A = trfrag(lds + HG_V, HP, 32 * ks, 16 * n, lane); acc[n] = MFMA16(A, B, acc[n]); }
         }
         const int fr = lane & 15, fq = lane >> 4;
-        bf16* lo = loc + (size_t)unit * 16384 + (16 * wave + fr) * 128 + 4 * fq;
+        bf16* lo = loc + (size_t)unit_c * 16384 + (16 * wave + fr) * 128 + 4 * fq;
 #pragma unroll
         for (int n = 0; n < 8; ++n) { v2u w; w.x = pk2(acc[n][0], acc[n][1]); w.y = pk2(acc[n][2], acc[n][3]); *(v2u*)(lo + 16 * n) = w; }
         __syncthreads();
     }
 }
-__device__ __forceinline__ void hg_pass_b(const Args& a, int tid, int G) {
+__device__ __forceinline__ void hg_pass_b(const Args& a, int tid, const Grp& gr) {
     const bf16* loc = (const bf16*)a.out; const float* dec = (const float*)(a.ws + WS_DEC); bf16* st = (bf16*)(a.ws + WS_S);
-    for (int idx = blockIdx.x * NT + tid; idx < 32 * 128 * 32; idx += G * NT) {
+    for (int L = gr.gi * NT + tid;; L += gr.GS * NT) {
+        int b_, j_; if (!grp_item(gr, L, 4 * 128 * 32, b_, j_)) break; const int idx = b_ * (4 * 128 * 32) + j_;
         const int bh = idx >> 12, k = (idx >> 5) & 127, v4 = idx & 31;
         f32x4 S = (f32x4){0.f, 0.f, 0.f, 0.f};
         const size_t e0 = (size_t)bh * 64 * 16384 + k * 128 + v4 * 4;
@@ -657,7 +699,7 @@
         }
     }
 }
-__device__ __forceinline__ void hg_pass_c(const Args& a, LAS unsigned char* lds, int tid, int lane, int wave, int G) {
+__device__ __forceinline__ void hg_pass_c(const Args& a, LAS unsigned char* lds, int tid, int lane, int wave, const Grp& gr) {
     const bf16* p = (const bf16*)(a.ws + WS_P); const bf16* stg = (const bf16*)(a.ws + WS_S); bf16* y = (bf16*)(a.ws + WS_H);
     const float* gain = a.in[10];
     const int fr = lane & 15, fq = lane >> 4;
@@ -666,12 +708,13 @@
         hg_ld_col(F, p, mm_, 2048 + h_ * 128, tid); hg_ld_col(Q, p, mm_, 1536 + h_ * 128, tid); hg_ld_lb(L, a.in[9], h_, tid); \
         tile_ld<2>(V, p + (size_t)mm_ * NIN0 + 2560 + h_ * 128, NIN0, tid); tile_ld<4>(S, stg + (size_t)(U) * 16384, 128, tid); \
         { const bf16* gp_ = p + (size_t)(mm_ + (tid >> 3)) * NIN0 + 3072 + h_ * 128 + (tid & 7) * 16; GR[0] = *(const v4u*)gp_; GR[1] = *(const v4u*)(gp_ + 8); } } while (0)
-    if ((int)blockIdx.x < 2048) HG_LOAD_C((int)blockIdx.x, fraw, qraw, lbl, vt, stt4, graw);
-    for (int unit = blockIdx.x; unit < 2048; unit += G) {
+    int Lc = gr.gi, unit = hg_unit(gr, Lc);
+    if (unit >= 0) HG_LOAD_C(unit, fraw, qraw, lbl, vt, stt4, graw);
+    for (; unit >= 0; ) {
         const int b = unit >> 8, h = (unit >> 6) & 3, c = unit & 63, m0 = b * SEQ + c * 64;
         unsigned short nfraw[16], nqraw[16]; float nlbl[3]; v4u nvt[2], nstt4[4], ngraw[2];
-        const int nu = unit + G;
-        if (nu < 2048) HG_LOAD_C(nu, nfraw, nqraw, nlbl, nvt, nstt4, ngraw);
+        Lc += gr.GS; const int nu = hg_unit(gr, Lc);
+        if (nu >= 0) HG_LOAD_C(nu, nfraw, nqraw, nlbl, nvt, nstt4, ngraw);
         const v4u g0 = graw[0], g1 = graw[1];
         {
             const int k = tid & 127, seg = tid >> 7;
@@ -688,7 +731,7 @@
         }
         tile_st<2>(vt, lds + HG_V, tid);
         tile_st<4>(stt4, lds + HG_S, tid);
-        if (nu < 2048) {
+        if (nu >= 0) {
 #pragma unroll
             for (int i = 0; i < 16; ++i) { fraw[i] = nfraw[i]; qraw[i] = nqraw[i]; }
             lbl[0] = nlbl[0]; lbl[1] = nlbl[1]; lbl[2] = nlbl[2]; vt[0] = nvt[0]; vt[1] = nvt[1];
@@ -752,15 +795,17 @@
             *(v4u*)yo = w0; *(v4u*)(yo + 8) = w1;
         }
         __syncthreads();
+        unit = nu;
     }
 }
 
 constexpr int SG_STAT = 0, SG_W = 1024, SG_V = 35840, SGVP = 528;
-__device__ __forceinline__ void phase_sgu(const Args& a, LAS unsigned char* lds, int tid, int lane, int wave, int G) {
+__device__ __forceinline__ void phase_sgu(const Args& a, LAS unsigned char* lds, int tid, int lane, int wave, const Grp& gr) {
     const bf16* z = (const bf16*)(a.ws + WS_P); bf16* y = (bf16*)(a.ws + WS_H);
     const float* lng = a.in[14]; const float* lnb = a.in[15]; const float* ws = a.in[16]; const float* bs = a.in[17];
     const int fr = lane & 15, fq = lane >> 4;
-    for (int unit = blockIdx.x; unit < 256; unit += G) {
+    for (int L = gr.gi;; L += gr.GS) {
+        int b_, j_; if (!grp_item(gr, L, 32, b_, j_)) break; const int unit = b_ * 32 + j_;
         const int m0 = unit * 128;
         LAS float* stt = (LAS float*)(lds + SG_STAT);
         {
@@ -852,55 +897,58 @@
     if (threadIdx.x < 16) MISC[threadIdx.x] = 0u;
     __syncthreads();
     const XcdBarrier xbar = xcd_barrier_post((unsigned*)(a.ws + WS_BAR), MISC + 8);
+    if (threadIdx.x == 0) MISC[11] = xb_add((unsigned*)(a.ws + WS_BAR) + GB_RANK(xbar.x), 1u);
     const int lo = a.ph_lo, hi = a.ph_hi;
 #define IN(k) (lo <= (k) && (k) < hi)
 #ifndef DBL_MASK
 #define DBL_MASK 0
 #endif
 #define REP(k) _Pragma("unroll 1") for (int rep_ = 0; rep_ <= ((DBL_MASK >> (k)) & 1); ++rep_)
-#define SEAM(k) do { if (IN(k) && IN((k) + 1)) { xcd_barrier(xbar); } } while (0)
+#define SEAM(k) do { if (IN(k) && IN((k) + 1)) { if ((k) == 0 || (k) == 7 || (k) == 10 || (k) == 14) xcd_barrier(xbar);   \
+        else { const Grp gb_ = make_grp(MISC); grp_barrier((unsigned*)(a.ws + WS_BAR), xbar.x, gb_); } \
+        if ((k) == 0) { if (threadIdx.x == 0) { unsigned dense = 0u; for (unsigned j_ = 0; j_ < 16u; ++j_) if (j_ < xbar.x && xb_ld((unsigned*)(a.ws + WS_BAR) + XB_XCNT(j_)) > 0u) ++dense; MISC[10] = dense; } __syncthreads(); } } } while (0)
 #define PHASE_VARS int tid = threadIdx.x; asm volatile("" : "+v"(tid)); int G = gridDim.x; asm volatile("" : "+s"(G)); \
     const int lane = tid & 63, wave = __builtin_amdgcn_readfirstlane(tid >> 6); (void)lane; (void)wave; \
-    bf16* const H = (bf16*)(a.ws + WS_H); bf16* const P = (bf16*)(a.ws + WS_P); const float* const modf = (const float*)(a.ws + WS_MODF); (void)H; (void)P; (void)modf;
+    const Grp gr = make_grp(MISC); (void)gr; bf16* const H = (bf16*)(a.ws + WS_H); bf16* const P = (bf16*)(a.ws + WS_P); const float* const modf = (const float*)(a.ws + WS_MODF); (void)H; (void)P; (void)modf;
 #define GEMM_RES(ph, l, ffn) if (IN(ph)) REP(ph) { PHASE_VARS \
         const bf16* Bt = (ffn) ? (const bf16*)(a.ws + WS_WFF2) + (size_t)(l) * 1024 * 4096 : (const bf16*)(a.ws + ((l) ? WS_WOUT1 : WS_WOUT0)); \
-        pg8::Gemm g{(ffn) ? P : H, Bt, M, 1024, (ffn) ? 4096 : 1024}; pg8::StaticOrder S; S.init(M, 1024, G, (int)blockIdx.x); \
+        pg8::Gemm g{(ffn) ? P : H, Bt, M, 1024, (ffn) ? 4096 : 1024}; GroupOrder S; S.init(1024, gr); \
         if ((ph) == 6) { pg8::EpiResGateBf<true> E{a.in[0], (bf16*)(a.ws + WS_XR), modf + (size_t)(l) * 8 * 6144 + ((ffn) ? 5 : 2) * 1024}; \
-            pg8::gemm_phase<pg8::EpiResGateBf<true>, pg8::StaticOrder, false, true>(lds, g, S, E); } \
+            pg8::gemm_phase<pg8::EpiResGateBf<true>, GroupOrder, false, true>(lds, g, S, E); } \
         else { pg8::EpiResGateBf<false> E{a.ws + WS_XR, (bf16*)(a.ws + WS_XR), modf + (size_t)(l) * 8 * 6144 + ((ffn) ? 5 : 2) * 1024}; \
-            pg8::gemm_phase<pg8::EpiResGateBf<false>, pg8::StaticOrder, false, true>(lds, g, S, E); } } SEAM(ph);
+            pg8::gemm_phase<pg8::EpiResGateBf<false>, GroupOrder, false, true>(lds, g, S, E); } } SEAM(ph);
 #define GEMM_FF1(ph, l) if (IN(ph)) REP(ph) { PHASE_VARS \
-        pg8::Gemm g{H, (const bf16*)(a.ws + WS_WFF1) + (size_t)(l) * 4096 * 1024, M, FF, 1024}; pg8::StaticOrder S; S.init(M, FF, G, (int)blockIdx.x); \
+        pg8::Gemm g{H, (const bf16*)(a.ws + WS_WFF1) + (size_t)(l) * 4096 * 1024, M, FF, 1024}; GroupOrder S; S.init(FF, gr); \
         pg8::EpiBf16<2> E{P, FF, nullptr}; \
-        pg8::gemm_phase<pg8::EpiBf16<2>, pg8::StaticOrder, true, true>(lds, g, S, E); } SEAM(ph);
+        pg8::gemm_phase<pg8::EpiBf16<2>, GroupOrder, true, true>(lds, g, S, E); } SEAM(ph);
 #define NORM(ph, l, ffn) if (IN(ph)) REP(ph) { PHASE_VARS \
-        phase_norm_bf(a, ((ffn) ? a.in[5] : a.in[4]) + (l) * 1024, (l), (ffn) ? 3 : 0, (ffn) ? 4 : 1, tid, lane, wave, G); } SEAM(ph);
+        phase_norm_bf(a, ((ffn) ? a.in[5] : a.in[4]) + (l) * 1024, (l), (ffn) ? 3 : 0, (ffn) ? 4 : 1, tid, lane, wave, gr); } SEAM(ph);
 
     if (a.ph_hi > NPH) grid.sync();
     if (IN(0)) REP(0) { PHASE_VARS phase_prologue(a, lds, tid, lane, wave, G); } SEAM(0);
-    if (IN(1)) REP(1) { PHASE_VARS phase_norm<true>(a, lds, a.in[0], a.in[4], 0, 0, 1, tid, lane, wave, G); } SEAM(1);
+    if (IN(1)) REP(1) { PHASE_VARS phase_norm<true>(a, lds, a.in[0], a.in[4], 0, 0, 1, tid, lane, wave, gr); } SEAM(1);
     if (IN(2)) REP(2) { PHASE_VARS
-        pg8::Gemm g{H, (const bf16*)(a.ws + WS_WIN0), M, NIN0, 1024}; pg8::StaticOrder S; S.init(M, NIN0, G, (int)blockIdx.x);
+        pg8::Gemm g{H, (const bf16*)(a.ws + WS_WIN0), M, NIN0, 1024}; GroupOrder S; S.init(NIN0, gr);
         pg8::EpiBf16<0> E{P, NIN0, nullptr};
-        pg8::gemm_phase<pg8::EpiBf16<0>, pg8::StaticOrder, true, true>(lds, g, S, E); } SEAM(2);
-    if (IN(3)) REP(3) { PHASE_VARS conv_mixer(a, tid, G); hg_pass_a(a, lds, tid, lane, wave, G); } SEAM(3);
-    if (IN(4)) REP(4) { PHASE_VARS hg_pass_b(a, tid, G); } SEAM(4);
-    if (IN(5)) REP(5) { PHASE_VARS hg_pass_c(a, lds, tid, lane, wave, G); } SEAM(5);
+        pg8::gemm_phase<pg8::EpiBf16<0>, GroupOrder, true, true>(lds, g, S, E); } SEAM(2);
+    if (IN(3)) REP(3) { PHASE_VARS conv_mixer(a, tid, gr); hg_pass_a(a, lds, tid, lane, wave, gr); } SEAM(3);
+    if (IN(4)) REP(4) { PHASE_VARS hg_pass_b(a, tid, gr); } SEAM(4);
+    if (IN(5)) REP(5) { PHASE_VARS hg_pass_c(a, lds, tid, lane, wave, gr); } SEAM(5);
     GEMM_RES(6, 0, false)
     NORM(7, 0, true)
     GEMM_FF1(8, 0)
     GEMM_RES(9, 0, true)
     NORM(10, 1, false)
     if (IN(11)) REP(11) { PHASE_VARS
-        pg8::Gemm g{H, (const bf16*)(a.ws + WS_WIN1), M, NIN1, 1024}; pg8::StaticOrder S; S.init(M, NIN1, G, (int)blockIdx.x);
+        pg8::Gemm g{H, (const bf16*)(a.ws + WS_WIN1), M, NIN1, 1024}; GroupOrder S; S.init(NIN1, gr);
         pg8::EpiBf16<1> E{P, NIN1, a.in[13]};
-        pg8::gemm_phase<pg8::EpiBf16<1>, pg8::StaticOrder, true, true>(lds, g, S, E); } SEAM(11);
-    if (IN(12)) REP(12) { PHASE_VARS phase_sgu(a, lds, tid, lane, wave, G); } SEAM(12);
+        pg8::gemm_phase<pg8::EpiBf16<1>, GroupOrder, true, true>(lds, g, S, E); } SEAM(11);
+    if (IN(12)) REP(12) { PHASE_VARS phase_sgu(a, lds, tid, lane, wave, gr); } SEAM(12);
     GEMM_RES(13, 1, false)
     NORM(14, 1, true)
     GEMM_FF1(15, 1)
     GEMM_RES(16, 1, true)
-    if (IN(17)) REP(17) { PHASE_VARS phase_final_norm(a, lane, wave, G); }
+    if (IN(17)) REP(17) { PHASE_VARS phase_final_norm(a, lane, wave, gr); }
 }
 }
 
```

Result: no change. 1.844 ms (-1.7%).
